# Kernel optimization log

Measured on AMD Instinct MI355X. Metric: run time of the kernel, lower is better.

The kernel has to match this reference:

```python
"""One inference step of a single-layer hybrid decoder trunk (parallel gated branches).

Each layer: u = RMSNorm(x); one combined input projection of u is split into
  - RG-LRU branch (width D_RNN): width-4 causal depthwise conv -> RG-LRU recurrence, times SiLU gate path
  - multi-scale causal pooling branch (width D_POOL, 4 channel groups, trailing windows 2/4/8/16):
    (trailing mean - token) -> per-group linear map -> per-channel scale, times SiLU gate path
  - memory cross-attention branch (4 heads x 256) into 256 memory tokens, times SiLU gate path
  - three per-channel merge gates (D_MODEL each).
Each branch is projected to D_MODEL by its row block of w_branch, the three are merged by
sigmoid gates, then one output projection w_out, then RMSNorm (sandwich post-norm), added to x.

Inputs:
  x_prompt (BATCH, SEQ, D_MODEL), x_sample (DEC_BATCH, DEC_SEQ, D_MODEL),
  mem_prompt (BATCH, N_MEM, D_MODEL),
  state_rglru_h (DEPTH, DEC_BATCH, D_RNN), state_conv (DEPTH, DEC_BATCH, CONV_W-1, D_RNN),
  state_pool (DEPTH, DEC_BATCH, POOL_HIST, D_POOL),
  cache_mem_k / cache_mem_v (DEPTH, DEC_BATCH, N_MEM, N_XHEADS, XHEAD_DIM), then weights.
Returns the tuple:
  (y_prompt (BATCH, SEQ, D_MODEL), y_sample (DEC_BATCH, DEC_SEQ, D_MODEL),
   new_h_prompt (DEPTH, BATCH, D_RNN), new_conv_prompt (DEPTH, BATCH, CONV_W-1, D_RNN),
   new_pool_prompt (DEPTH, BATCH, POOL_HIST, D_POOL),
   mem_k_prompt (DEPTH, BATCH, N_MEM, N_XHEADS, XHEAD_DIM), mem_v_prompt (same),
   new_h_sample (DEPTH, DEC_BATCH, D_RNN), new_conv_sample (DEPTH, DEC_BATCH, CONV_W-1, D_RNN),
   new_pool_sample (DEPTH, DEC_BATCH, POOL_HIST, D_POOL))
"""
import jax, jax.numpy as jnp
from jax import lax

D_MODEL = 2048
BATCH = 4
SEQ = 2048
DEPTH = 1
DEC_BATCH = 128
DEC_SEQ = 1
PAST_LEN = 16384

D_RNN = D_MODEL // 2
N_RNN_BLOCKS = 8
RNN_BLOCK = D_RNN // N_RNN_BLOCKS
CONV_W = 4
LRU_C = 8.0
D_POOL = D_MODEL // 2
POOL_WINDOWS = (2, 4, 8, 16)
N_POOL_GROUPS = len(POOL_WINDOWS)
POOL_GROUP = D_POOL // N_POOL_GROUPS
POOL_HIST = max(POOL_WINDOWS) - 1
N_MEM = 256
N_XHEADS = 4
XHEAD_DIM = D_MODEL // 8
D_X = N_XHEADS * XHEAD_DIM
N_BRANCH = 3
D_MIX = D_RNN + D_POOL + D_X
D_IN = 2 * D_MIX + N_BRANCH * D_MODEL
EPS = 1e-6


def rmsnorm(x, g):
    xf = x.astype(jnp.float32)
    y = xf * lax.rsqrt(jnp.mean(xf * xf, axis=-1, keepdims=True) + EPS)
    return (y * g.astype(jnp.float32)).astype(x.dtype)


def causal_conv(x, buf, w, b):
    L = x.shape[1]
    ext = jnp.concatenate([buf.astype(x.dtype), x], axis=1)
    out = b + sum(w[k] * ext[:, k:k + L] for k in range(CONV_W))
    return out, ext[:, -(CONV_W - 1):]


def rg_lru(x, h0, w_a, b_a, w_x, b_x, lam):
    B, L, _ = x.shape
    xb = x.reshape(B, L, N_RNN_BLOCKS, RNN_BLOCK)
    r = jax.nn.sigmoid((jnp.einsum('blnd,nde->blne', xb, w_a).reshape(B, L, D_RNN) + b_a).astype(jnp.float32))
    i = jax.nn.sigmoid((jnp.einsum('blnd,nde->blne', xb, w_x).reshape(B, L, D_RNN) + b_x).astype(jnp.float32))
    log_a = -LRU_C * r * jax.nn.softplus(-lam.astype(jnp.float32))
    a = jnp.exp(log_a)
    mult = jnp.sqrt(-jnp.expm1(2.0 * log_a))
    bterm = mult * i * x.astype(jnp.float32)
    bterm = bterm.at[:, 0].add(a[:, 0] * h0.astype(jnp.float32))

    def combine(lhs, rhs):
        a1, b1 = lhs
        a2, b2 = rhs
        return a1 * a2, a2 * b1 + b2

    _, h = lax.associative_scan(combine, (a, bterm), axis=1)
    return h.astype(x.dtype), h[:, -1].astype(x.dtype)


def pool_mix(x, hist, pos, w_pool, pool_scale):
    L = x.shape[1]
    ext = jnp.concatenate([hist.astype(jnp.float32), x.astype(jnp.float32)], axis=1)
    cs = jnp.concatenate([jnp.zeros_like(ext[:, :1]), jnp.cumsum(ext, axis=1)], axis=1)
    end = cs[:, POOL_HIST + 1:POOL_HIST + 1 + L]
    xf = x.astype(jnp.float32)
    outs = []
    for g, w in enumerate(POOL_WINDOWS):
        c0, c1 = g * POOL_GROUP, (g + 1) * POOL_GROUP
        start = cs[:, POOL_HIST + 1 - w:POOL_HIST + 1 - w + L, c0:c1]
        cnt = jnp.minimum(pos + 1, w).astype(jnp.float32)[None, :, None]
        d = (end[..., c0:c1] - start) / cnt - xf[..., c0:c1]
        outs.append(jnp.einsum('bld,de->ble', d, w_pool[g].astype(jnp.float32)))
    out = jnp.concatenate(outs, axis=-1) * pool_scale.astype(jnp.float32)
    return out.astype(x.dtype), ext[:, -POOL_HIST:].astype(x.dtype)


def mem_kv(mem, g_mem, w_kv):
    B, M, _ = mem.shape
    kv = rmsnorm(mem, g_mem) @ w_kv
    k, v = jnp.split(kv, 2, axis=-1)
    return k.reshape(B, M, N_XHEADS, XHEAD_DIM), v.reshape(B, M, N_XHEADS, XHEAD_DIM)


def cross_attn(q, k, v):
    B, L = q.shape[:2]
    s = jnp.einsum('blhd,bmhd->bhlm', q, k).astype(jnp.float32) * (XHEAD_DIM ** -0.5)
    p = jax.nn.softmax(s, axis=-1)
    o = jnp.einsum('bhlm,bmhd->blhd', p.astype(v.dtype), v)
    return o.reshape(B, L, D_X)


def layer(x, pos, conv_buf, h0, pool_hist, mem_k, mem_v, g_pre, w_in, conv_w, conv_b,
          w_rg_a, b_rg_a, w_rg_x, b_rg_x, lru_lambda, w_pool, pool_scale, w_branch, w_out, g_post):
    B, L, _ = x.shape
    u = rmsnorm(x, g_pre)
    z = u @ w_in
    cuts = [D_RNN, 2 * D_RNN, 2 * D_RNN + D_POOL, 2 * D_RNN + 2 * D_POOL,
            2 * D_RNN + 2 * D_POOL + D_X, 2 * D_MIX]
    xr, gr, xp, gp, q, gx, gates = jnp.split(z, cuts, axis=-1)
    xr_c, new_conv = causal_conv(xr, conv_buf, conv_w, conv_b)
    h, h_last = rg_lru(xr_c, h0, w_rg_a, b_rg_a, w_rg_x, b_rg_x, lru_lambda)
    o_r = h * jax.nn.silu(gr)
    o_p, new_hist = pool_mix(xp, pool_hist, pos, w_pool, pool_scale)
    o_p = o_p * jax.nn.silu(gp)
    o_x = cross_attn(q.reshape(B, L, N_XHEADS, XHEAD_DIM), mem_k, mem_v) * jax.nn.silu(gx)
    y_r = o_r @ w_branch[:D_RNN]
    y_p = o_p @ w_branch[D_RNN:D_RNN + D_POOL]
    y_x = o_x @ w_branch[D_RNN + D_POOL:]
    gs = jax.nn.sigmoid(gates.astype(jnp.float32)).reshape(B, L, N_BRANCH, D_MODEL).astype(x.dtype)
    merged = gs[:, :, 0] * y_r + gs[:, :, 1] * y_p + gs[:, :, 2] * y_x
    out = merged @ w_out
    return x + rmsnorm(out, g_post), new_conv, h_last, new_hist


def setup_inputs(seed: int = 0) -> dict:
    key = jax.random.key(seed)
    ks = jax.random.split(key, 32)
    f32 = jnp.float32

    def nrm(k, shape, scale):
        return jax.random.normal(k, shape, f32) * scale

    a0 = jax.random.uniform(ks[12], (DEPTH, D_RNN), f32, 0.9, 0.999) ** (1.0 / LRU_C)
    return {
        'x_prompt': nrm(ks[0], (BATCH, SEQ, D_MODEL), 1.0),
        'x_sample': nrm(ks[1], (DEC_BATCH, DEC_SEQ, D_MODEL), 1.0),
        'mem_prompt': nrm(ks[2], (BATCH, N_MEM, D_MODEL), 1.0),
        'state_rglru_h': nrm(ks[3], (DEPTH, DEC_BATCH, D_RNN), 0.5),
        'state_conv': nrm(ks[4], (DEPTH, DEC_BATCH, CONV_W - 1, D_RNN), 1.0),
        'state_pool': nrm(ks[5], (DEPTH, DEC_BATCH, POOL_HIST, D_POOL), 1.0),
        'cache_mem_k': nrm(ks[6], (DEPTH, DEC_BATCH, N_MEM, N_XHEADS, XHEAD_DIM), 1.0),
        'cache_mem_v': nrm(ks[7], (DEPTH, DEC_BATCH, N_MEM, N_XHEADS, XHEAD_DIM), 1.0),
        'g_pre': 1.0 + nrm(ks[8], (DEPTH, D_MODEL), 0.05),
        'w_in': nrm(ks[9], (DEPTH, D_MODEL, D_IN), D_MODEL ** -0.5),
        'conv_w': nrm(ks[10], (DEPTH, CONV_W, D_RNN), CONV_W ** -0.5),
        'conv_b': nrm(ks[11], (DEPTH, D_RNN), 0.02),
        'w_rg_a': nrm(ks[13], (DEPTH, N_RNN_BLOCKS, RNN_BLOCK, RNN_BLOCK), RNN_BLOCK ** -0.5),
        'b_rg_a': nrm(ks[14], (DEPTH, D_RNN), 0.02),
        'w_rg_x': nrm(ks[15], (DEPTH, N_RNN_BLOCKS, RNN_BLOCK, RNN_BLOCK), RNN_BLOCK ** -0.5),
        'b_rg_x': nrm(ks[16], (DEPTH, D_RNN), 0.02),
        'lru_lambda': jnp.log(a0) - jnp.log1p(-a0),
        'w_pool': nrm(ks[17], (DEPTH, N_POOL_GROUPS, POOL_GROUP, POOL_GROUP), POOL_GROUP ** -0.5),
        'pool_scale': 1.0 + nrm(ks[18], (DEPTH, D_POOL), 0.05),
        'g_mem': 1.0 + nrm(ks[19], (DEPTH, D_MODEL), 0.05),
        'w_kv': nrm(ks[20], (DEPTH, D_MODEL, 2 * D_X), D_MODEL ** -0.5),
        'w_branch': nrm(ks[21], (DEPTH, D_MIX, D_MODEL), (D_MIX // N_BRANCH) ** -0.5),
        'w_out': nrm(ks[22], (DEPTH, D_MODEL, D_MODEL), D_MODEL ** -0.5),
        'g_post': 1.0 + nrm(ks[23], (DEPTH, D_MODEL), 0.05),
    }


def reference(x_prompt, x_sample, mem_prompt, state_rglru_h, state_conv, state_pool,
              cache_mem_k, cache_mem_v, g_pre, w_in, conv_w, conv_b, w_rg_a, b_rg_a,
              w_rg_x, b_rg_x, lru_lambda, w_pool, pool_scale, g_mem, w_kv, w_branch,
              w_out, g_post):
    B, S, _ = x_prompt.shape
    pos_p = jnp.arange(S, dtype=jnp.int32)
    pos_s = PAST_LEN + jnp.arange(x_sample.shape[1], dtype=jnp.int32)
    yp, ys = x_prompt, x_sample
    hp_l, cp_l, pp_l, mk_l, mv_l, hs_l, cs_l, ps_l = [], [], [], [], [], [], [], []
    for l in range(DEPTH):
        lw = (g_pre[l], w_in[l], conv_w[l], conv_b[l], w_rg_a[l], b_rg_a[l], w_rg_x[l],
              b_rg_x[l], lru_lambda[l], w_pool[l], pool_scale[l], w_branch[l], w_out[l], g_post[l])
        mk, mv = mem_kv(mem_prompt, g_mem[l], w_kv[l])
        zc = jnp.zeros((B, CONV_W - 1, D_RNN), yp.dtype)
        zh = jnp.zeros((B, D_RNN), yp.dtype)
        zp = jnp.zeros((B, POOL_HIST, D_POOL), yp.dtype)
        yp, c_p, h_p, p_p = layer(yp, pos_p, zc, zh, zp, mk, mv, *lw)
        ys, c_s, h_s, p_s = layer(ys, pos_s, state_conv[l], state_rglru_h[l], state_pool[l],
                                  cache_mem_k[l], cache_mem_v[l], *lw)
        hp_l.append(h_p); cp_l.append(c_p); pp_l.append(p_p); mk_l.append(mk); mv_l.append(mv)
        hs_l.append(h_s); cs_l.append(c_s); ps_l.append(p_s)
    new_h_prompt = jnp.stack(hp_l)
    new_conv_prompt = jnp.stack(cp_l)
    new_pool_prompt = jnp.stack(pp_l)
    mem_k_prompt = jnp.stack(mk_l)
    mem_v_prompt = jnp.stack(mv_l)
    new_h_sample = jnp.stack(hs_l)
    new_conv_sample = jnp.stack(cs_l)
    new_pool_sample = jnp.stack(ps_l)
    return (yp, ys, new_h_prompt, new_conv_prompt, new_pool_prompt, mem_k_prompt, mem_v_prompt,
            new_h_sample, new_conv_sample, new_pool_sample)
```

## Files before the change

kernel.hip:

```cpp
#include <hip/hip_runtime.h>
#include <hip/hip_cooperative_groups.h>
#include <cstdio>
#include <cstdint>
namespace cg = cooperative_groups;

#define LAS __attribute__((address_space(3)))
typedef unsigned short bf16_t;
typedef short bf16x8 __attribute__((ext_vector_type(8)));
typedef short bf16x4 __attribute__((ext_vector_type(4)));
typedef float f32x4 __attribute__((ext_vector_type(4)));
typedef float f32x2 __attribute__((ext_vector_type(2)));
typedef unsigned u32x4 __attribute__((ext_vector_type(4)));
typedef unsigned u32x2 __attribute__((ext_vector_type(2)));

#ifndef MK_N_LAUNCHES
#define MK_N_LAUNCHES 1
#endif
#ifndef CG_SEAM_MASK
#define CG_SEAM_MASK 0
#endif
#define USE_CG_SEAM(k) (((CG_SEAM_MASK) >> (k)) & 1)
#ifndef PROBE_REPEAT
#define PROBE_REPEAT -1
#endif

constexpr int DM = 2048, NBATCH = 4, SEQ = 2048, NS = 128;
constexpr int MP = NBATCH * SEQ;
constexpr int MTOT = MP + NS;
constexpr int MPAD = 8448;
constexpr int DIN = 12288, DMIX = 3072, NMEM = 256;
constexpr int ZC_XR = 0, ZC_GR = 1024, ZC_XP = 2048, ZC_GP = 3072, ZC_Q = 4096, ZC_GX = 5120, ZC_GT = 6144;
constexpr float EPS = 1e-6f;
constexpr float LOG2E = 1.4426950408889634f;

constexpr size_t OFF_Y = 0;
constexpr size_t OFF_NHP = 17039360, OFF_NCP = 17043456, OFF_NPP = 17055744, OFF_MEMK = 17117184, OFF_MEMV = 18165760;
constexpr size_t OFF_NHS = 19214336, OFF_NCS = 19345408, OFF_NPS = 19738624, OUT_TOTAL = 21704704;

constexpr size_t MiB = 1u << 20;
constexpr size_t WS_CTL = 0, WS_WINT = 1 * MiB, WS_WKVT = 49 * MiB, WS_WBT = 57 * MiB, WS_WOT = 69 * MiB, WS_WRGT = 77 * MiB, WS_WPT = 77 * MiB + 512 * 1024;
constexpr size_t WS_U = 78 * MiB, WS_MEMN = 111 * MiB, WS_KB = 115 * MiB, WS_VT = 117 * MiB, WS_Z = 119 * MiB, WS_OALL = 317 * MiB, WS_PART = 367 * MiB;
constexpr size_t WS_MERGED = 433 * MiB, WS_OUTB = 466 * MiB, WS_END = 500 * MiB;
constexpr size_t WS_GR = WS_CTL + 256 * 1024;
constexpr size_t CTL_ZERO_BYTES = 65536;
constexpr int LDS_BYTES = 147456;
constexpr int LDS_MISC_OFF = 147200;

struct Params {
    const float* x_prompt; const float* x_sample; const float* mem; const float* st_h; const float* st_conv; const float* st_pool;
    const float* cache_k; const float* cache_v; const float* g_pre; const float* w_in; const float* conv_w; const float* conv_b;
    const float* w_rg_a; const float* b_rg_a; const float* w_rg_x; const float* b_rg_x; const float* lam; const float* w_pool;
    const float* pool_scale; const float* g_mem; const float* w_kv; const float* w_branch; const float* w_out; const float* g_post;
    float* out; unsigned char* ws; int ph_lo, ph_hi;
};

__device__ __forceinline__ unsigned f2bf(float f) { unsigned u = __builtin_bit_cast(unsigned, f); return (u + 0x7fffu + ((u >> 16) & 1u)) >> 16; }
__device__ __forceinline__ unsigned pk2(float lo, float hi) { unsigned r; asm volatile("v_cvt_pk_bf16_f32 %0, %1, %2" : "=v"(r) : "v"(lo), "v"(hi)); return r; }
__device__ __forceinline__ float bf_lo(unsigned u) { return __builtin_bit_cast(float, u << 16); }
__device__ __forceinline__ float bf_hi(unsigned u) { return __builtin_bit_cast(float, u & 0xffff0000u); }
__device__ __forceinline__ float bf2f(bf16_t b) { return __builtin_bit_cast(float, ((unsigned)b) << 16); }
__device__ __forceinline__ unsigned cvt_pk_bf16(float lo, float hi) { unsigned r; asm volatile("v_cvt_pk_bf16_f32 %0, %1, %2" : "=v"(r) : "v"(lo), "v"(hi)); return r; }
__device__ __forceinline__ float wave_sum(float v) {
#pragma unroll
    for (int o = 1; o < 64; o <<= 1) v += __shfl_xor(v, o);
    return v;
}
__device__ __forceinline__ float wave_max(float v) {
#pragma unroll
    for (int o = 1; o < 64; o <<= 1) v = fmaxf(v, __shfl_xor(v, o));
    return v;
}
__device__ __forceinline__ float sigmoid_f(float x) { return __builtin_amdgcn_rcpf(1.0f + __builtin_amdgcn_exp2f(-x * LOG2E)); }
__device__ __forceinline__ float silu_f(float x) { return x * sigmoid_f(x); }


#define XB_TMO      128
#define XB_XCNT(j)  (256  + 64 * (j))
#define XB_XSUB(j)  (1280 + 64 * (j))
#define XB_XGEN(j)  (2304 + 64 * (j))
#define XB_TOP      3328
#define XB_TOPGEN   3392
#define XCD_BAR_WORDS 3456
#define XB_SPIN_CAP (1u << 18)
__device__ __forceinline__ unsigned xb_ld(unsigned* p)              { return __hip_atomic_load(p, __ATOMIC_RELAXED, __HIP_MEMORY_SCOPE_AGENT); }
__device__ __forceinline__ unsigned xb_add(unsigned* p, unsigned v) { return __hip_atomic_fetch_add(p, v, __ATOMIC_RELAXED, __HIP_MEMORY_SCOPE_AGENT); }
__device__ __forceinline__ unsigned xb_xcc_id() { return (unsigned)__builtin_amdgcn_s_getreg((3 << 11) | 20) & 0xFu; }
#define XB_SPIN(cond, bar) do { unsigned _sp = 0; while (cond) { __builtin_amdgcn_s_sleep(1); \
    if ((++_sp & 255u) == 0u) { if (xb_ld(&(bar)[XB_TMO])) break; if (_sp > XB_SPIN_CAP) { atomicAdd(&(bar)[XB_TMO], 1u); break; } } } } while (0)
struct XcdBarrier { unsigned* bar; unsigned x; volatile LAS unsigned* st; };
__device__ __forceinline__ XcdBarrier xcd_barrier_post(unsigned* bar, volatile LAS unsigned* st) {
    XcdBarrier b; b.bar = bar; b.x = xb_xcc_id(); b.st = st;
    if (threadIdx.x == 0) (void)xb_add(&bar[XB_XCNT(b.x)], 1u);
    return b;
}
__device__ __forceinline__ void xcd_barrier_complete(unsigned* bar, unsigned x, unsigned& nloc, unsigned& nx) {
    const unsigned G = gridDim.x * gridDim.y * gridDim.z;
    unsigned sum, cnt, mine, sp = 0u;
    for (;;) {
        sum = 0u; cnt = 0u; mine = 0u;
#pragma unroll
        for (unsigned j = 0; j < 16; ++j) { const unsigned c = xb_ld(&bar[XB_XCNT(j)]); sum += c; cnt += (c > 0u) ? 1u : 0u; mine = (j == x) ? c : mine; }
        if (sum == G) break;
        __builtin_amdgcn_s_sleep(1);
        if ((++sp & 255u) == 0u) { if (xb_ld(&bar[XB_TMO])) break; if (sp > XB_SPIN_CAP) { atomicAdd(&bar[XB_TMO], 1u); break; } }
    }
    nloc = mine > 0u ? mine : 1u; nx = cnt > 0u ? cnt : 1u;
}
__device__ __forceinline__ void xcd_barrier(const XcdBarrier& b) {
    asm volatile("s_waitcnt vmcnt(0)" ::: "memory");
    __syncthreads();
    if (threadIdx.x == 0) {
        unsigned* bar = b.bar;
        __builtin_amdgcn_s_waitcnt(0);
        unsigned nloc = b.st[0], nx = b.st[1];
        if (nloc == 0u) { xcd_barrier_complete(bar, b.x, nloc, nx); b.st[0] = nloc; b.st[1] = nx; }
        const unsigned old = xb_add(&bar[XB_XSUB(b.x)], 1u);
        const unsigned gen = old / nloc;
        if (old + 1u == (gen + 1u) * nloc) {
            __builtin_amdgcn_fence(__ATOMIC_RELEASE, "agent");
            asm volatile("s_waitcnt vmcnt(0)" ::: "memory");
            const unsigned og = xb_add(&bar[XB_TOP], 1u);
            const unsigned tg = og / nx;
            if (og + 1u == (tg + 1u) * nx) xb_add(&bar[XB_TOPGEN], 1u);
            else XB_SPIN(xb_ld(&bar[XB_TOPGEN]) == tg, bar);
            __builtin_amdgcn_fence(__ATOMIC_ACQUIRE, "agent");
            xb_add(&bar[XB_XGEN(b.x)], 1u);
            asm volatile("s_waitcnt vmcnt(0)" ::: "memory");
        } else {
            XB_SPIN(xb_ld(&bar[XB_XGEN(b.x)]) == gen, bar);
            __builtin_amdgcn_fence(__ATOMIC_ACQUIRE, "agent");
            asm volatile("s_waitcnt vmcnt(0)" ::: "memory");
        }
    }
    __syncthreads();
}

namespace pg8 {
constexpr int BM = 256, BK = 64, HALF = 128, HTB = HALF * BK * 2, STAGE_BYTES = 8 * HTB, NXCD = 8, WGM = 4;
__device__ __forceinline__ int lds_byte(int r, int c) { const int st = (r >> 4) * 2 + (c >> 5), rr = r & 15, cc = c & 31, ob = rr * 64 + cc * 2; return st * 1024 + (ob ^ (((ob >> 9) & 1) << 5)); }
__device__ __forceinline__ void stage_rc(int b, int& R, int& C) { const int st = b / 1024, sb = b % 1024, swz = sb ^ (((sb >> 9) & 1) << 5); R = (st >> 1) * 16 + swz / 64; C = (st & 1) * 32 + (swz % 64) / 2; }
__device__ __forceinline__ int perm32(int rho) { const int n = rho >> 4, i = rho & 15; return 8 * (i >> 2) + 4 * n + (i & 3); }

struct Unit { const char* A; const char* B; int pm, pn, kind, aux, nt, half, ks, grp; };
struct TileOrder {
    int nM, nN, nwg;
    __device__ __forceinline__ void init(int nM_, int nN_) { nM = nM_; nN = nN_; nwg = nM_ * nN_; }
    __device__ __forceinline__ void map(int L, int& pm, int& pn) const {
        int wgid = L; { const int q = nwg / NXCD, r = nwg % NXCD, xcd = wgid % NXCD, off = wgid / NXCD; wgid = (xcd < r ? xcd * (q + 1) : r * (q + 1) + (xcd - r) * q) + off; }
        const int nig = WGM * nN, gid = wgid / nig, fm = gid * WGM, gsz = (nM - fm) < WGM ? (nM - fm) : WGM;
        pm = fm + ((wgid % nig) % gsz); pn = (wgid % nig) / gsz;
    }
};

template <class Epi, class Sched>
__device__ __forceinline__ void gemm_phase(LAS unsigned char* lds, const int lda, const int ldb, const Sched& S, const Epi& E) {
    const int tid = threadIdx.x, wid = __builtin_amdgcn_readfirstlane(tid >> 6), lane = tid & 63, wr = wid >> 2, wc = wid & 3, fr = lane & 15, fq = lane >> 4;
    unsigned voffA[2], voffB[2];
#pragma unroll
    for (int i = 0; i < 2; ++i) { int R, C; stage_rc(tid * 16 + i * 8192, R, C); const int Rb = (R & ~31) + perm32(R & 31);
        voffA[i] = (unsigned)(R * lda + C) * 2u; voffB[i] = (unsigned)(Rb * ldb + C) * 2u; }
    const size_t kstep = (size_t)(BK * 2);
    const size_t hstepA = (size_t)HALF * lda * 2, hstepB = (size_t)HALF * ldb * 2;
    const unsigned ldsw = (unsigned)wid * 1024u;
    const int aoff = lds_byte(wr * 64 + fr, fq * 8), boff = lds_byte(wc * 32 + fr, fq * 8);
#define PG8_SA(b, h) (((b) * 2 + (h)) * HTB)
#define PG8_SB(b, h) ((4 + (b) * 2 + (h)) * HTB)
#define PG8_STAGE(bufoff, gbase, voff) do { _Pragma("unroll") for (int _i = 0; _i < 2; ++_i) \
        __builtin_amdgcn_global_load_lds((const unsigned*)((const char*)(gbase) + (voff)[_i]), (LAS unsigned*)(lds + (bufoff) + ldsw + _i * 8192), 16, 0, 0); } while (0)
#define PG8_LDA(dst, b, h) do { _Pragma("unroll") for (int m = 0; m < 4; ++m) _Pragma("unroll") for (int k = 0; k < 2; ++k) dst[m][k] = *(const LAS bf16x8*)(lds + PG8_SA(b, h) + aoff + m * 2048 + k * 1024); } while (0)
#define PG8_LDB(dst, b, h) do { _Pragma("unroll") for (int n = 0; n < 2; ++n) _Pragma("unroll") for (int k = 0; k < 2; ++k) dst[n][k] = *(const LAS bf16x8*)(lds + PG8_SB(b, h) + boff + n * 2048 + k * 1024); } while (0)
#define PG8_MMA(ai, bj, At, Bt) do { __builtin_amdgcn_s_setprio(1); _Pragma("unroll") for (int m = 0; m < 4; ++m) _Pragma("unroll") for (int n = 0; n < 2; ++n) _Pragma("unroll") for (int k = 0; k < 2; ++k) \
        acc[ai][bj][m][n] = __builtin_amdgcn_mfma_f32_16x16x32_bf16(Bt[n][k], At[m][k], acc[ai][bj][m][n], 0, 0, 0); __builtin_amdgcn_s_setprio(0); } while (0)
#define PG8_WAIT_V(n) asm volatile("s_waitcnt vmcnt(" #n ")" ::: "memory")
#define PG8_WAIT_L(n) asm volatile("s_waitcnt lgkmcnt(" #n ")" ::: "memory")
#define PG8_BAR __builtin_amdgcn_s_barrier()
#define PG8_SCHED __builtin_amdgcn_sched_barrier(0)
    Unit cur, nxt; int ui = 0;
    if (!S.next(0, cur)) return;
    f32x4 acc[2][2][4][2];
#pragma unroll
    for (int a = 0; a < 2; ++a)
#pragma unroll
        for (int b = 0; b < 2; ++b)
#pragma unroll
            for (int m = 0; m < 4; ++m)
#pragma unroll
                for (int n = 0; n < 2; ++n) acc[a][b][m][n] = (f32x4){0.f, 0.f, 0.f, 0.f};
    bf16x8 At[4][2], B0[2][2], B1[2][2];
    const char* cA = cur.A; const char* cB = cur.B;
    PG8_STAGE(PG8_SB(0, 0), cB, voffB); PG8_STAGE(PG8_SB(0, 1), cB + hstepB, voffB); PG8_STAGE(PG8_SA(0, 0), cA, voffA); PG8_STAGE(PG8_SA(0, 1), cA + hstepA, voffA);
    if (wr == 1) PG8_BAR;
    PG8_WAIT_V(2); PG8_BAR;
    PG8_STAGE(PG8_SB(1, 0), cB + kstep, voffB); PG8_STAGE(PG8_SA(1, 0), cA + kstep, voffA); PG8_STAGE(PG8_SB(1, 1), cB + hstepB + kstep, voffB);
    PG8_WAIT_V(6); PG8_BAR;
    for (;;) {
        const bool has_next = S.next(ui + 1, nxt);
        const char* nA = has_next ? nxt.A : cA; const char* nB = has_next ? nxt.B : cB;
        const int nt = cur.nt; const bool full = (cur.half == 0);
        for (int t = 0; t < nt; t += 2) {
            const bool last = (t == nt - 2);
            if (last && has_next) S.a_ready(nxt);
            const char* a1 = cA + (size_t)(t + 1) * kstep;
            const char* a2 = last ? nA : cA + (size_t)(t + 2) * kstep; const char* b2 = last ? nB : cB + (size_t)(t + 2) * kstep;
            const char* a3 = a2 + kstep; const char* b3 = b2 + kstep;
            PG8_LDB(B0, 0, 0); PG8_LDB(B1, 0, 1); PG8_SCHED; PG8_LDA(At, 0, 0); PG8_STAGE(PG8_SA(1, 1), a1 + hstepA, voffA);
            PG8_WAIT_V(8); PG8_WAIT_L(0); PG8_BAR; PG8_MMA(0, 0, At, B0); PG8_MMA(0, 1, At, B1); PG8_BAR; PG8_SCHED;
            PG8_LDA(At, 0, 1); PG8_STAGE(PG8_SB(0, 0), b2, voffB); PG8_STAGE(PG8_SB(0, 1), b2 + hstepB, voffB); PG8_STAGE(PG8_SA(0, 0), a2, voffA);
            PG8_WAIT_V(8); PG8_WAIT_L(0); PG8_BAR; if (full) { PG8_MMA(1, 0, At, B0); PG8_MMA(1, 1, At, B1); } PG8_BAR; PG8_SCHED;
            PG8_LDB(B0, 1, 0); PG8_LDB(B1, 1, 1); PG8_SCHED; PG8_LDA(At, 1, 0); PG8_STAGE(PG8_SA(0, 1), a2 + hstepA, voffA);
            PG8_WAIT_V(8); PG8_WAIT_L(0); PG8_BAR; PG8_MMA(0, 0, At, B0); PG8_MMA(0, 1, At, B1); PG8_BAR; PG8_SCHED;
            PG8_LDA(At, 1, 1); PG8_STAGE(PG8_SB(1, 0), b3, voffB); PG8_STAGE(PG8_SB(1, 1), b3 + hstepB, voffB); PG8_STAGE(PG8_SA(1, 0), a3, voffA);
            PG8_WAIT_V(8); PG8_WAIT_L(0); PG8_BAR; if (full) { PG8_MMA(1, 0, At, B0); PG8_MMA(1, 1, At, B1); } PG8_BAR; PG8_SCHED;
        }
        if (wr == 0) PG8_BAR;
        E(acc, cur, wr, wc, fr, fq);
        if (!has_next) break;
#pragma unroll
        for (int a = 0; a < 2; ++a)
#pragma unroll
            for (int b = 0; b < 2; ++b)
#pragma unroll
                for (int m = 0; m < 4; ++m)
#pragma unroll
                    for (int n = 0; n < 2; ++n) acc[a][b][m][n] = (f32x4){0.f, 0.f, 0.f, 0.f};
        cur = nxt; cA = nA; cB = nB; ++ui;
        if (wr == 1) PG8_BAR;
    }
    PG8_WAIT_V(0);
    PG8_BAR;
#undef PG8_SA
#undef PG8_SB
#undef PG8_STAGE
#undef PG8_LDA
#undef PG8_LDB
#undef PG8_MMA
#undef PG8_WAIT_V
#undef PG8_WAIT_L
#undef PG8_BAR
#undef PG8_SCHED
}
}

constexpr int SLAB_FLOATS = 32 * 512 * 4;
constexpr int CW_CNT = 4096;
constexpr int CNT_P1S = 0, CNT_P1KV = 48, CNT_P3S = 80, CNT_P4S = 88;
constexpr int CW_DONE4 = 10240;
constexpr int CW_DONE = 13312;
template <int NSL, bool HALF, int KS>
__device__ __forceinline__ unsigned share_body(f32x4 (&acc)[2][2][4][2], const float* slabs, int tid) {
    unsigned mask = 0;
    const f32x4* p0 = (const f32x4*)slabs + tid;
#pragma unroll
    for (int c = 0; c < (HALF ? 8 : 16); ++c) { if (c % NSL != KS) continue;
        const int ai = c >> 3, bj = (c >> 2) & 1, m = c & 3; mask |= 1u << c;
#pragma unroll
        for (int s = 0; s < NSL; ++s) { if (s == KS) continue;
            acc[ai][bj][m][0] += p0[(size_t)s * (SLAB_FLOATS / 4) + (size_t)(c * 2 + 0) * 512]; acc[ai][bj][m][1] += p0[(size_t)s * (SLAB_FLOATS / 4) + (size_t)(c * 2 + 1) * 512]; }
        asm volatile("" ::: "memory"); }
    return mask;
}
template <int NSL, bool HALF>
__device__ __forceinline__ unsigned splitk_share(f32x4 (&acc)[2][2][4][2], float* slabs, int ks, unsigned* cnt, volatile LAS unsigned* misc) {
    int tid_ = threadIdx.x; asm volatile("" : "+v"(tid_));
    const int tid = tid_;
    {
      const unsigned long long pa = (unsigned long long)(slabs + (size_t)ks * SLAB_FLOATS);
      const unsigned plo = __builtin_amdgcn_readfirstlane((unsigned)pa), phi = __builtin_amdgcn_readfirstlane((unsigned)(pa >> 32));
      const __amdgpu_buffer_rsrc_t rs = __builtin_amdgcn_make_buffer_rsrc((void*)(((unsigned long long)phi << 32) | plo), (short)0, SLAB_FLOATS * 4, 0x00020000);
#pragma unroll
      for (int ai = 0; ai < (HALF ? 1 : 2); ++ai)
#pragma unroll
          for (int bj = 0; bj < 2; ++bj)
#pragma unroll
              for (int m = 0; m < 4; ++m)
#pragma unroll
                  for (int n = 0; n < 2; ++n) __builtin_amdgcn_raw_buffer_store_b128(__builtin_bit_cast(u32x4, acc[ai][bj][m][n]), rs, (unsigned)tid * 16u, ((((ai * 2 + bj) * 4 + m) * 2 + n) * 512) * 16, 16); }
    asm volatile("s_waitcnt vmcnt(0)" ::: "memory");
    __syncthreads();
    if (tid == 0) {
        (void)__hip_atomic_fetch_add(cnt, 1u, __ATOMIC_RELAXED, __HIP_MEMORY_SCOPE_AGENT);
        unsigned spins = 0;
        if (ks < (HALF ? 8 : 16))
        while (__hip_atomic_load(cnt, __ATOMIC_RELAXED, __HIP_MEMORY_SCOPE_AGENT) < (unsigned)NSL) { __builtin_amdgcn_s_sleep(2); if (++spins > (1u << 21)) break; }
        __builtin_amdgcn_fence(__ATOMIC_ACQUIRE, "agent"); asm volatile("s_waitcnt vmcnt(0)" ::: "memory");
    }
    __syncthreads();
    unsigned mask = 0;
    if (NSL >= 1 && ks == 0) mask = share_body<NSL, HALF, 0>(acc, slabs, tid);
    if (NSL >= 2 && ks == 1) mask = share_body<NSL, HALF, (NSL >= 2 ? 1 : 0)>(acc, slabs, tid);
    if (NSL >= 3 && ks == 2) mask = share_body<NSL, HALF, (NSL >= 3 ? 2 : 0)>(acc, slabs, tid);
    if (NSL >= 4 && ks == 3) mask = share_body<NSL, HALF, (NSL >= 4 ? 3 : 0)>(acc, slabs, tid);
    if (NSL >= 5 && ks == 4) mask = share_body<NSL, HALF, (NSL >= 5 ? 4 : 0)>(acc, slabs, tid);
    if (NSL >= 6 && ks == 5) mask = share_body<NSL, HALF, (NSL >= 6 ? 5 : 0)>(acc, slabs, tid);
    if (NSL >= 7 && ks == 6) mask = share_body<NSL, HALF, (NSL >= 7 ? 6 : 0)>(acc, slabs, tid);
    if (NSL >= 8 && ks == 7) mask = share_body<NSL, HALF, (NSL >= 8 ? 7 : 0)>(acc, slabs, tid);
    return mask;
}

__device__ __forceinline__ void publish_count(unsigned* ctr) {
    asm volatile("s_waitcnt vmcnt(0)" ::: "memory"); __syncthreads();
    if (threadIdx.x == 0) { __builtin_amdgcn_fence(__ATOMIC_RELEASE, "agent"); asm volatile("s_waitcnt vmcnt(0)" ::: "memory"); __hip_atomic_fetch_add(ctr, 1u, __ATOMIC_RELAXED, __HIP_MEMORY_SCOPE_AGENT); }
}
__device__ __forceinline__ void publish_count_wt(unsigned* ctr) {
    asm volatile("s_waitcnt vmcnt(0)" ::: "memory"); __syncthreads();
    if (threadIdx.x == 0) __hip_atomic_fetch_add(ctr, 1u, __ATOMIC_RELAXED, __HIP_MEMORY_SCOPE_AGENT);
}
__device__ __forceinline__ void poll_count(unsigned* ctr, unsigned need) {
    unsigned spins = 0;
    while (__hip_atomic_load(ctr, __ATOMIC_RELAXED, __HIP_MEMORY_SCOPE_AGENT) < need) { __builtin_amdgcn_s_sleep(4); if (++spins > (1u << 21)) break; }
    __builtin_amdgcn_fence(__ATOMIC_ACQUIRE, "agent"); asm volatile("s_waitcnt vmcnt(0)" ::: "memory");
}

__device__ __forceinline__ bf16_t* gate_frag_ptr(bf16_t* Z, int pm, int colbase, int f) {
    const int tid = threadIdx.x;
    return Z + (size_t)(pm * 256 + 16 * f + (tid >> 5)) * DIN + colbase + (tid & 31) * 8;
}
struct SchedP1 {
    int mode; int G, c; pg8::TileOrder to; const char* U; const char* WinT; const char* MEMN; const char* WkvT;
    __device__ __forceinline__ void a_ready(const pg8::Unit&) const {}
    __device__ __forceinline__ bool next(int i, pg8::Unit& u) const {
        const int L = i * G + c;
        int e;
        if (mode == 1) e = L;
        else { if (L < 32 * 48) { int pm, pn; to.map(L, pm, pn); u.A = U + (size_t)pm * 256 * 2048 * 2; u.B = WinT + (size_t)pn * 256 * 2048 * 2; u.pm = pm; u.pn = pn; u.kind = 0; u.nt = 32; u.half = 0; u.ks = 0; u.grp = 0; return true; }
            if (mode == 0) return false;
            e = L - 32 * 48; }
        if (e >= 80) return false;
        u.nt = 32; u.ks = 0; u.grp = 0;
        if (e < 32) { const int pm = e & 3, pn = e >> 2;
            u.A = MEMN + (size_t)pm * 256 * 2048 * 2; u.B = WkvT + (size_t)pn * 256 * 2048 * 2; u.pm = pm; u.pn = pn; u.kind = 2; u.half = 0; }
        else { const int t = e - 32;
            u.A = U + (size_t)32 * 256 * 2048 * 2; u.B = WinT + (size_t)t * 256 * 2048 * 2; u.pm = 32; u.pn = t; u.kind = 1; u.half = 1; }
        return true;
    }
};
template <bool EXTRA>
struct EpiP1T {
    bf16_t* Z; float* out; bf16_t* KB; bf16_t* VT; float* slabs; unsigned* cnt; volatile LAS unsigned* misc; unsigned* done;
    __device__ __forceinline__ void publish(int which) const {
        asm volatile("s_waitcnt vmcnt(0)" ::: "memory"); __syncthreads();
        if (threadIdx.x == 0) { __builtin_amdgcn_fence(__ATOMIC_RELEASE, "agent"); asm volatile("s_waitcnt vmcnt(0)" ::: "memory"); __hip_atomic_fetch_add(done + 64 * which, 1u, __ATOMIC_RELAXED, __HIP_MEMORY_SCOPE_AGENT); }
    }
    __device__ __forceinline__ void operator()(f32x4 (&acc)[2][2][4][2], const pg8::Unit& u, int wr, int wc, int fr, int fq) const {
        const int row0 = u.pm * 256 + wr * 64 + fr, col0 = u.pn * 256 + wc * 32 + 8 * fq;
        unsigned cm = 0xffffu;

        if (!EXTRA || u.kind != 2) {
            const int seg = u.pn >> 2;
            const int act = (seg >= 6) ? 2 : ((seg & 1) ? 1 : 0);
#pragma unroll
            for (int ai = 0; ai < 2; ++ai) { if (ai == 1 && u.half) break;
#pragma unroll
                for (int m = 0; m < 4; ++m) { bf16_t* rowp = Z + (size_t)(row0 + ai * 128 + m * 16) * DIN + col0;
#pragma unroll
                    for (int bj = 0; bj < 2; ++bj) { if (EXTRA && !((cm >> ((ai * 2 + bj) * 4 + m)) & 1u)) continue;
                        f32x4 v0 = acc[ai][bj][m][0], v1 = acc[ai][bj][m][1];
                        if (act == 1) {
#pragma unroll
                            for (int j = 0; j < 4; ++j) { v0[j] = silu_f(v0[j]); v1[j] = silu_f(v1[j]); } }
                        else if (act == 2) {
#pragma unroll
                            for (int j = 0; j < 4; ++j) { v0[j] = sigmoid_f(v0[j]); v1[j] = sigmoid_f(v1[j]); } }
                        u32x4 w; w.x = cvt_pk_bf16(v0[0], v0[1]); w.y = cvt_pk_bf16(v0[2], v0[3]); w.z = cvt_pk_bf16(v1[0], v1[1]); w.w = cvt_pk_bf16(v1[2], v1[3]);
                        bf16_t* dst = rowp + bj * 128;
                        if (!EXTRA && act == 2) dst = gate_frag_ptr(Z, u.pm, u.pn * 256, (ai * 4 + m) * 2 + bj);
                        __builtin_nontemporal_store(w, (u32x4*)dst); } } }
            if (EXTRA) publish(1);
        } else {
            const bool isV = u.pn >= 4;
            const int c0 = isV ? col0 - 1024 : col0;
            float* ob = out + (isV ? OFF_MEMV : OFF_MEMK);
#pragma unroll
            for (int ai = 0; ai < 2; ++ai)
#pragma unroll
                for (int m = 0; m < 4; ++m) { const int row = row0 + ai * 128 + m * 16;
#pragma unroll
                    for (int bj = 0; bj < 2; ++bj) { if (!((cm >> ((ai * 2 + bj) * 4 + m)) & 1u)) continue;
                        const f32x4 v0 = acc[ai][bj][m][0], v1 = acc[ai][bj][m][1]; const int col = c0 + bj * 128;
                        __builtin_nontemporal_store(v0, (f32x4*)(ob + (size_t)row * 1024 + col)); __builtin_nontemporal_store(v1, (f32x4*)(ob + (size_t)row * 1024 + col + 4));
                        if (!isV) { u32x4 w; w.x = cvt_pk_bf16(v0[0], v0[1]); w.y = cvt_pk_bf16(v0[2], v0[3]); w.z = cvt_pk_bf16(v1[0], v1[1]); w.w = cvt_pk_bf16(v1[2], v1[3]);
                            *(u32x4*)(KB + (size_t)row * 1024 + col) = w; }
                        else {
#pragma unroll
                            for (int j = 0; j < 4; ++j) { VT[(size_t)(col + j) * 1024 + row] = (bf16_t)f2bf(v0[j]); VT[(size_t)(col + 4 + j) * 1024 + row] = (bf16_t)f2bf(v1[j]); } } } }
            publish(0);
        }
    }
};
__device__ __forceinline__ void wait_done(unsigned* done) {
    if (threadIdx.x == 0) { unsigned spins = 0;
        while (__hip_atomic_load(done, __ATOMIC_RELAXED, __HIP_MEMORY_SCOPE_AGENT) < 32u || __hip_atomic_load(done + 64, __ATOMIC_RELAXED, __HIP_MEMORY_SCOPE_AGENT) < 48u) { __builtin_amdgcn_s_sleep(8); if (++spins > (1u << 21)) break; }
        __builtin_amdgcn_fence(__ATOMIC_ACQUIRE, "agent"); asm volatile("s_waitcnt vmcnt(0)" ::: "memory"); }
    __syncthreads();
}
struct SchedP3 {
    int G, c; pg8::TileOrder to; const char* OALL; const char* WbT;
    __device__ __forceinline__ void a_ready(const pg8::Unit&) const {}
    __device__ __forceinline__ bool next(int i, pg8::Unit& u) const {
        const int nmine = (32 * 8 - c + G - 1) / G;
        int e = 96;
        if (G == 256) {
            int qm, qn; to.map(c, qm, qn);
            if (qm < 12) { if (i == 0) e = qm * 8 + qn; else i -= 1; }
        }
        if (e >= 96 && i < 3 * nmine) { const int ti = i / 3, j = i - 3 * ti; const int L = ti * G + c;
            int pm, pn; to.map(L, pm, pn);
            u.A = OALL + ((size_t)pm * 256 * DMIX + (size_t)j * 1024) * 2; u.B = WbT + ((size_t)pn * 256 * DMIX + (size_t)j * 1024) * 2; u.pm = pm; u.pn = pn; u.kind = 0; u.aux = j; u.nt = 16; u.half = 0; u.ks = 0; u.grp = 0; return true; }
        if (G != 256) e = (i - 3 * nmine) * G + c;
        if (e >= 96) return false;
        const int pn = e / 12, r = e - 12 * pn, j = r >> 2, k4 = r & 3;
        u.A = OALL + ((size_t)32 * 256 * DMIX + (size_t)j * 1024 + (size_t)k4 * 256) * 2; u.B = WbT + ((size_t)pn * 256 * DMIX + (size_t)j * 1024 + (size_t)k4 * 256) * 2;
        u.pm = 32; u.pn = pn; u.kind = 1; u.aux = j; u.nt = 4; u.half = 1; u.ks = r; u.grp = pn; return true;
    }
};
struct EpiP3 {
    const bf16_t* Z; bf16_t* PART; bf16_t* MERGED; float* slabs; unsigned* cnt; volatile LAS unsigned* misc; unsigned* done3;
    __device__ __forceinline__ void operator()(f32x4 (&acc)[2][2][4][2], const pg8::Unit& u, int wr, int wc, int fr, int fq) const {
        const int row0 = u.pm * 256 + wr * 64 + fr, col0 = u.pn * 256 + wc * 32 + 8 * fq, j = u.aux;
        if (u.kind == 0) {
            const __amdgpu_buffer_rsrc_t mrs = __builtin_amdgcn_make_buffer_rsrc((void*)MERGED, (short)0, (int)((size_t)MPAD * DM * 2), 0x00020000);
#pragma unroll
            for (int ai = 0; ai < 2; ++ai) {
                u32x4 g[4][2], pp[4][2];
#pragma unroll
                for (int m = 0; m < 4; ++m)
#pragma unroll
                    for (int bj = 0; bj < 2; ++bj) g[m][bj] = __builtin_nontemporal_load((const u32x4*)gate_frag_ptr((bf16_t*)Z, u.pm, ZC_GT + j * DM + u.pn * 256, (ai * 4 + m) * 2 + bj));
#pragma unroll
                for (int m = 0; m < 4; ++m)
#pragma unroll
                    for (int bj = 0; bj < 2; ++bj) { pp[m][bj] = (u32x4){0u, 0u, 0u, 0u}; if (j > 0) pp[m][bj] = *(const u32x4*)(PART + ((size_t)((u.pm * 8 + u.pn) * 16 + (ai * 4 + m) * 2 + bj) * 512 + threadIdx.x) * 8); }
#pragma unroll
                for (int m = 0; m < 4; ++m) { const size_t row = (size_t)(row0 + ai * 128 + m * 16);
#pragma unroll
                    for (int bj = 0; bj < 2; ++bj) { const int col = col0 + bj * 128;
                        const u32x4 gg = g[m][bj], q = pp[m][bj];
                        f32x4 p0 = (f32x4){bf_lo(q.x), bf_hi(q.x), bf_lo(q.y), bf_hi(q.y)}, p1 = (f32x4){bf_lo(q.z), bf_hi(q.z), bf_lo(q.w), bf_hi(q.w)};
                        const f32x4 a0 = acc[ai][bj][m][0], a1 = acc[ai][bj][m][1];
                        p0[0] += bf_lo(gg.x) * a0[0]; p0[1] += bf_hi(gg.x) * a0[1]; p0[2] += bf_lo(gg.y) * a0[2]; p0[3] += bf_hi(gg.y) * a0[3];
                        p1[0] += bf_lo(gg.z) * a1[0]; p1[1] += bf_hi(gg.z) * a1[1]; p1[2] += bf_lo(gg.w) * a1[2]; p1[3] += bf_hi(gg.w) * a1[3];
                        u32x4 w; w.x = cvt_pk_bf16(p0[0], p0[1]); w.y = cvt_pk_bf16(p0[2], p0[3]); w.z = cvt_pk_bf16(p1[0], p1[1]); w.w = cvt_pk_bf16(p1[2], p1[3]);
                        if (j < 2) *(u32x4*)(PART + ((size_t)((u.pm * 8 + u.pn) * 16 + (ai * 4 + m) * 2 + bj) * 512 + threadIdx.x) * 8) = w;
                        else __builtin_amdgcn_raw_buffer_store_b128(w, mrs, (unsigned)(row * DM + col) * 2u, 0, 16); } }
            }
            if (j == 2) publish_count_wt(done3 + 64 * u.pm);
        } else {
#pragma unroll
            for (int m = 0; m < 4; ++m) { const size_t row = (size_t)(row0 + m * 16);
#pragma unroll
                for (int bj = 0; bj < 2; ++bj) { const int col = col0 + bj * 128;
                    const u32x4 g = __builtin_nontemporal_load((const u32x4*)(Z + row * DIN + ZC_GT + j * DM + col));
                    f32x4& a0 = acc[0][bj][m][0]; f32x4& a1 = acc[0][bj][m][1];
                    a0[0] *= bf_lo(g.x); a0[1] *= bf_hi(g.x); a0[2] *= bf_lo(g.y); a0[3] *= bf_hi(g.y);
                    a1[0] *= bf_lo(g.z); a1[1] *= bf_hi(g.z); a1[2] *= bf_lo(g.w); a1[3] *= bf_hi(g.w); } }
            const __amdgpu_buffer_rsrc_t mrs2 = __builtin_amdgcn_make_buffer_rsrc((void*)MERGED, (short)0, (int)((size_t)MPAD * DM * 2), 0x00020000);
            const unsigned cm = splitk_share<12, true>(acc, slabs + (size_t)u.grp * 12 * SLAB_FLOATS, u.ks, cnt + 64 * u.grp, misc);
#pragma unroll
            for (int m = 0; m < 4; ++m) { const size_t row = (size_t)(row0 + m * 16);
#pragma unroll
                for (int bj = 0; bj < 2; ++bj) { if (!((cm >> (bj * 4 + m)) & 1u)) continue;
                    const int col = col0 + bj * 128; const f32x4 p0 = acc[0][bj][m][0], p1 = acc[0][bj][m][1];
                    u32x4 w; w.x = cvt_pk_bf16(p0[0], p0[1]); w.y = cvt_pk_bf16(p0[2], p0[3]); w.z = cvt_pk_bf16(p1[0], p1[1]); w.w = cvt_pk_bf16(p1[2], p1[3]);
                    __builtin_amdgcn_raw_buffer_store_b128(w, mrs2, (unsigned)(row * DM + col) * 2u, 0, 16); } }
            publish_count_wt(done3 + 64 * 32);
        }
    }
};
struct SchedP4 {
    int G, c; pg8::TileOrder to; const char* MERGED; const char* WoT; unsigned* done3;
    __device__ __forceinline__ bool next(int i, pg8::Unit& u) const {
        int e = -1;
        if (G == 256) {
            int qm, qn; to.map(c, qm, qn);
            if (qm >= 12 && qm < 16) { if (i == 0) e = (qm - 12) * 8 + qn; else i -= 1; }
        }
        const int L = i * G + c;
        if (e < 0 && L < 32 * 8) { int pm, pn; to.map(L, pm, pn);
            u.A = MERGED + (size_t)pm * 256 * DM * 2; u.B = WoT + (size_t)pn * 256 * DM * 2; u.pm = pm; u.pn = pn; u.kind = 0; u.aux = 0; u.nt = 32; u.half = 0; u.ks = 0; u.grp = 0; return true; }
        if (G != 256) e = L - 32 * 8 - 48;
        if (e < 0 || e >= 32) return false;
        const int pn = e >> 2, ks = e & 3;
        u.A = MERGED + ((size_t)32 * 256 * DM + (size_t)ks * 512) * 2; u.B = WoT + ((size_t)pn * 256 * DM + (size_t)ks * 512) * 2; u.pm = 32; u.pn = pn; u.kind = 1; u.aux = 0; u.nt = 8; u.half = 1; u.ks = ks; u.grp = pn; return true;
    }
    __device__ __forceinline__ void a_ready(const pg8::Unit& n) const {
        if (threadIdx.x == 0) poll_count(done3 + 64 * n.pm, n.kind == 0 ? 8u : 96u);
        asm volatile("" ::: "memory"); __builtin_amdgcn_s_barrier(); asm volatile("" ::: "memory");
    }
};
struct EpiP4 {
    bf16_t* OUTF; float* slabs; unsigned* cnt; volatile LAS unsigned* misc; unsigned* done4;
    __device__ __forceinline__ void operator()(f32x4 (&acc)[2][2][4][2], const pg8::Unit& u, int wr, int wc, int fr, int fq) const {
        const int row0 = u.pm * 256 + wr * 64 + fr, col0 = u.pn * 256 + wc * 32 + 8 * fq;
        const __amdgpu_buffer_rsrc_t ors = __builtin_amdgcn_make_buffer_rsrc((void*)OUTF, (short)0, (int)((size_t)MPAD * DM * 2), 0x00020000);
        unsigned cm = 0xffffu;
        if (u.kind != 0) cm = splitk_share<4, true>(acc, slabs + (size_t)u.grp * 4 * SLAB_FLOATS, u.ks, cnt + 64 * u.grp, misc);
#pragma unroll
        for (int ai = 0; ai < 2; ++ai) { if (ai == 1 && u.half) break;
#pragma unroll
            for (int m = 0; m < 4; ++m) { const unsigned ooff = (unsigned)((row0 + ai * 128 + m * 16) * DM + col0) * 2u;
#pragma unroll
                for (int bj = 0; bj < 2; ++bj) { if (!((cm >> ((ai * 2 + bj) * 4 + m)) & 1u)) continue;
                    const f32x4 v0 = acc[ai][bj][m][0], v1 = acc[ai][bj][m][1];
                    u32x4 w; w.x = cvt_pk_bf16(v0[0], v0[1]); w.y = cvt_pk_bf16(v0[2], v0[3]); w.z = cvt_pk_bf16(v1[0], v1[1]); w.w = cvt_pk_bf16(v1[2], v1[3]);
                    __builtin_amdgcn_raw_buffer_store_b128(w, ors, ooff, bj * 256, 16); } } }
        publish_count_wt(done4 + 64 * u.pm);
    }
};

__device__ __forceinline__ void p0_transpose_item(const float* W, int N, bf16_t* WT, int ldt, LAS float* scr, int kb, int nb, int lane) {
    const int k0 = 64 * kb, n0 = 64 * nb;
    f32x4 v[16];
#pragma unroll
    for (int i = 0; i < 16; ++i) { const int idx = lane + 64 * i; v[i] = __builtin_nontemporal_load((const f32x4*)(W + (size_t)(k0 + (idx >> 4)) * N + n0 + 4 * (idx & 15))); }
#pragma unroll
    for (int i = 0; i < 16; ++i) { const int idx = lane + 64 * i, kr = idx >> 4; *(LAS f32x4*)(scr + kr * 68 + ((4 * (idx & 15)) ^ (((kr >> 3) & 3) << 3))) = v[i]; }
    asm volatile("s_waitcnt lgkmcnt(0)" ::: "memory");
    const int c = lane & 7;
#pragma unroll
    for (int j = 0; j < 8; ++j) { const int n = (lane >> 3) + 8 * j; const LAS float* s = scr + (8 * c) * 68 + (n ^ ((c & 3) << 3));
        u32x4 o; o.x = pk2(s[0 * 68], s[1 * 68]); o.y = pk2(s[2 * 68], s[3 * 68]); o.z = pk2(s[4 * 68], s[5 * 68]); o.w = pk2(s[6 * 68], s[7 * 68]);
        *(u32x4*)(WT + (size_t)(n0 + n) * ldt + k0 + 8 * c) = o; }
    asm volatile("s_waitcnt lgkmcnt(0)" ::: "memory");
}
__device__ __forceinline__ void rms_row_to_bf16(const float* xrow, const float* g, bf16_t* orow, int lane) {
    const f32x4* xr = (const f32x4*)xrow + lane; const f32x4* gr = (const f32x4*)g + lane;
    f32x4 v[8]; float s = 0.f;
#pragma unroll
    for (int j = 0; j < 8; ++j) { v[j] = __builtin_nontemporal_load(xr + 64 * j); s += (v[j].x * v[j].x + v[j].y * v[j].y) + (v[j].z * v[j].z + v[j].w * v[j].w); }
    const float rs = 1.0f / sqrtf(wave_sum(s) * (1.0f / DM) + EPS);
    u32x2* o8 = (u32x2*)orow + lane;
#pragma unroll
    for (int j = 0; j < 8; ++j) { const f32x4 gg = gr[64 * j]; u32x2 w; w.x = pk2(v[j].x * rs * gg.x, v[j].y * rs * gg.y); w.y = pk2(v[j].z * rs * gg.z, v[j].w * rs * gg.w); o8[64 * j] = w; }
}
__device__ __forceinline__ void p0_prologue(const Params& P, LAS unsigned char* lds, int G, int wave, int lane) {
    LAS float* scr = (LAS float*)(lds + wave * 17408);
    const int gw = blockIdx.x * 8 + wave, NGW = G * 8;
    bf16_t* WinT = (bf16_t*)(P.ws + WS_WINT); bf16_t* WkvT = (bf16_t*)(P.ws + WS_WKVT);
    bf16_t* WrgT = (bf16_t*)(P.ws + WS_WRGT); bf16_t* WpT = (bf16_t*)(P.ws + WS_WPT);
    constexpr int I_WIN = 32 * 192, I_WKV = 32 * 32, I_RG = 2 * 8 * 4, I_WP = 4 * 16;
    constexpr int NITEMS = I_WIN + I_WKV + I_RG + I_WP;
    for (int it = gw; it < NITEMS; it += NGW) {
        int r = it;
        if (r < I_WIN) { p0_transpose_item(P.w_in, DIN, WinT, 2048, scr, r / 192, r % 192, lane); continue; } r -= I_WIN;
        if (r < I_WKV) { p0_transpose_item(P.w_kv, 2048, WkvT, 2048, scr, r / 32, r % 32, lane); continue; } r -= I_WKV;
        if (r < I_RG) { const int gate = r >> 5, blk = (r >> 2) & 7, sub = r & 3;
            p0_transpose_item((gate ? P.w_rg_x : P.w_rg_a) + blk * 16384, 128, WrgT + (size_t)(gate * 8 + blk) * 16384, 128, scr, sub >> 1, sub & 1, lane); continue; } r -= I_RG;
        { const int grp = r >> 4, sub = r & 15;
            p0_transpose_item(P.w_pool + grp * 65536, 256, WpT + (size_t)grp * 65536, 256, scr, sub >> 2, sub & 3, lane); }
    }
    { unsigned long long* GR = (unsigned long long*)(P.ws + WS_GR); for (int i = blockIdx.x * 512 + threadIdx.x; i < 4 * 8 * 16 * 128; i += G * 512) GR[i] = ~0ull; }
    bf16_t* U = (bf16_t*)(P.ws + WS_U); bf16_t* MEMN = (bf16_t*)(P.ws + WS_MEMN);
    for (int m = gw; m < MPAD + 1024; m += NGW) {
        if (m < MP) rms_row_to_bf16(P.x_prompt + (size_t)m * DM, P.g_pre, U + (size_t)m * DM, lane);
        else if (m < MTOT) rms_row_to_bf16(P.x_sample + (size_t)(m - MP) * DM, P.g_pre, U + (size_t)m * DM, lane);
        else if (m < MPAD) { u32x2* o8 = (u32x2*)(U + (size_t)m * DM) + lane;
#pragma unroll
            for (int j = 0; j < 8; ++j) o8[64 * j] = (u32x2){0u, 0u}; }
        else rms_row_to_bf16(P.mem + (size_t)(m - MPAD) * DM, P.g_mem, MEMN + (size_t)(m - MPAD) * DM, lane);
    }
}

__device__ __forceinline__ void deferred_prep(const Params& P, LAS unsigned char* lds, int G, int wave, int lane) {
    const int first = (G == 256) ? 80 : 0, nw = G - first;
    if ((int)blockIdx.x < first) return;
    LAS float* scr = (LAS float*)(lds + wave * 17408);
    const int gw = ((int)blockIdx.x - first) * 8 + wave, NGW = nw * 8;
    bf16_t* WbT = (bf16_t*)(P.ws + WS_WBT); bf16_t* WoT = (bf16_t*)(P.ws + WS_WOT);
    constexpr int I_WB = 48 * 32, I_WO = 32 * 32;
    for (int it = gw; it < I_WB + I_WO; it += NGW) {
        if (it < I_WB) p0_transpose_item(P.w_branch, 2048, WbT, 3072, scr, it / 32, it % 32, lane);
        else { const int r = it - I_WB; p0_transpose_item(P.w_out, 2048, WoT, 2048, scr, r / 32, r % 32, lane); }
    }
    for (int r = gw; r < NS * 14 + NS * 2; r += NGW) {
        const float* src; float* dst;
        if (r < NS * 14) { const int s = r / 14, k = r - 14 * s; src = P.st_pool + ((size_t)s * 15 + k + 1) * 1024; dst = P.out + OFF_NPS + ((size_t)s * 15 + k) * 1024; }
        else { const int q = r - NS * 14, s = q >> 1, k = q & 1; src = P.st_conv + ((size_t)s * 3 + k + 1) * 1024; dst = P.out + OFF_NCS + ((size_t)s * 3 + k) * 1024; }
#pragma unroll
        for (int j = 0; j < 4; ++j) __builtin_nontemporal_store(__builtin_nontemporal_load((const f32x4*)src + 64 * j + lane), (f32x4*)dst + 64 * j + lane);
    }
}

__device__ __forceinline__ f32x2 ldz2(const bf16_t* p) { const unsigned u = *(const unsigned*)p; return (f32x2){bf_lo(u), bf_hi(u)}; }
__device__ __forceinline__ f32x2 lds2(const LAS unsigned char* p) { const unsigned u = *(const LAS unsigned*)p; return (f32x2){bf_lo(u), bf_hi(u)}; }
__device__ __forceinline__ u32x4 mul_bf16x8(u32x4 a, u32x4 b) {
    u32x4 o; o.x = pk2(bf_lo(a.x) * bf_lo(b.x), bf_hi(a.x) * bf_hi(b.x)); o.y = pk2(bf_lo(a.y) * bf_lo(b.y), bf_hi(a.y) * bf_hi(b.y));
    o.z = pk2(bf_lo(a.z) * bf_lo(b.z), bf_hi(a.z) * bf_hi(b.z)); o.w = pk2(bf_lo(a.w) * bf_lo(b.w), bf_hi(a.w) * bf_hi(b.w)); return o;
}
__device__ __forceinline__ float one_minus_sq(float x, float a) {
    const float p = -x * (1.0f + x * (0.5f + x * 0.16666667f));
    const float d = __builtin_fmaf(-a, a, 1.0f);
    return x > -0.01f ? p : d;
}
constexpr unsigned long long GR_EMPTY = ~0ull;

template <bool SAMPLE>
__device__ __forceinline__ void rglru_unit(const Params& P, LAS unsigned char* lds, int b, int n, int c) {
    constexpr int NMT = SAMPLE ? 2 : 16;
    constexpr int NROW = NMT * 16;
    int tid_ = threadIdx.x; asm volatile("" : "+v"(tid_));
    const int tid = tid_, wid = __builtin_amdgcn_readfirstlane(tid >> 6), lane = tid & 63, fr = lane & 15, fq = lane >> 4;
    const bf16_t* Z = (const bf16_t*)(P.ws + WS_Z); bf16_t* OALL = (bf16_t*)(P.ws + WS_OALL); const bf16_t* WrgT = (const bf16_t*)(P.ws + WS_WRGT);
    unsigned long long* GR = (unsigned long long*)(P.ws + WS_GR);
    constexpr int XS = 272;
    LAS unsigned char* XR = lds; LAS unsigned char* HO = lds; LAS unsigned char* XC = lds + 259 * XS;
    const int rowbase = SAMPLE ? MP + 32 * c : b * SEQ + c * 256;
    __syncthreads();
    if (!SAMPLE) {
        u32x4 xv[9];
#pragma unroll
        for (int i = 0; i < 9; ++i) { const int v = tid + 512 * i, row = v >> 4, cv = v & 15; int t = c * 256 - 3 + row; t = t < 0 ? 0 : (t > SEQ - 1 ? SEQ - 1 : t);
            xv[i] = __builtin_nontemporal_load((const u32x4*)(Z + (size_t)(b * SEQ + t) * DIN + ZC_XR + n * 128 + cv * 8)); }
#pragma unroll
        for (int i = 0; i < 9; ++i) { const int v = tid + 512 * i, row = v >> 4, cv = v & 15; const bool neg = (c * 256 - 3 + row) < 0;
            if (row < 259) *(LAS u32x4*)(XR + row * XS + cv * 16) = neg ? (u32x4){0u, 0u, 0u, 0u} : xv[i]; }
    }
    bf16x8 wa[4], wx[4];
    { const bf16_t* pa = WrgT + ((size_t)(0 * 8 + n) * 128 + 16 * wid + fr) * 128 + 8 * fq; const bf16_t* px = WrgT + ((size_t)(1 * 8 + n) * 128 + 16 * wid + fr) * 128 + 8 * fq;
#pragma unroll
      for (int ks = 0; ks < 4; ++ks) { wa[ks] = *(const bf16x8*)(pa + 32 * ks); wx[ks] = *(const bf16x8*)(px + 32 * ks); } }
    const int e = n * 128 + 16 * wid + fr;
    const float c8 = -8.0f * log1pf(expf(-P.lam[e]));
    const float nbaL = -P.b_rg_a[e] * LOG2E, nbxL = -P.b_rg_x[e] * LOG2E, c8L = c8 * LOG2E, c82 = 2.0f * c8;
    {
      const int cp = tid & 63, seg = tid >> 6, ch = n * 128 + 2 * cp;
      const f32x2 w0 = *(const f32x2*)(P.conv_w + 0 * 1024 + ch), w1 = *(const f32x2*)(P.conv_w + 1 * 1024 + ch), w2 = *(const f32x2*)(P.conv_w + 2 * 1024 + ch), w3 = *(const f32x2*)(P.conv_w + 3 * 1024 + ch);
      const f32x2 cb = *(const f32x2*)(P.conv_b + ch);
      if (!SAMPLE) {
          __syncthreads();
          const int r0 = 32 * seg;
          f32x2 x3 = lds2(XR + (r0 + 0) * XS + 4 * cp), x2 = lds2(XR + (r0 + 1) * XS + 4 * cp), x1 = lds2(XR + (r0 + 2) * XS + 4 * cp);
#pragma unroll 8
          for (int i = 0; i < 32; ++i) { const int t = c * 256 + r0 + i;
              const f32x2 x0 = lds2(XR + (r0 + i + 3) * XS + 4 * cp);
              const f32x2 xc = cb + w0 * x3 + w1 * x2 + w2 * x1 + w3 * x0;
              *(LAS unsigned*)(XC + (r0 + i) * XS + 4 * cp) = pk2(xc.x, xc.y);
              if (t >= SEQ - 3) *(f32x2*)(P.out + OFF_NCP + (size_t)(b * 3 + (t - (SEQ - 3))) * 1024 + ch) = x0;
              x3 = x2; x2 = x1; x1 = x0; }
      } else {
#pragma unroll
          for (int i = 0; i < 4; ++i) { const int sl = 4 * seg + i, s = 32 * c + sl;
              const f32x2 x3 = *(const f32x2*)(P.st_conv + (size_t)(s * 3 + 0) * 1024 + ch), x2 = *(const f32x2*)(P.st_conv + (size_t)(s * 3 + 1) * 1024 + ch), x1 = *(const f32x2*)(P.st_conv + (size_t)(s * 3 + 2) * 1024 + ch);
              const f32x2 x0 = ldz2(Z + (size_t)(MP + s) * DIN + ZC_XR + ch);
              const f32x2 xc = cb + w0 * x3 + w1 * x2 + w2 * x1 + w3 * x0;
              *(LAS unsigned*)(XC + sl * XS + 4 * cp) = pk2(xc.x, xc.y);
              *(f32x2*)(P.out + OFF_NCS + (size_t)(s * 3 + 2) * 1024 + ch) = x0; }
      } }
    __syncthreads();
    unsigned cumA[NMT][2], hloc[NMT][2];
    float Ac = 1.f, Hc = 0.f;
#pragma unroll
    for (int mt = 0; mt < NMT; ++mt) {
        f32x4 racc = (f32x4){0.f, 0.f, 0.f, 0.f}, iacc = racc;
#pragma unroll
        for (int ks = 0; ks < 4; ++ks) { const bf16x8 a = *(const LAS bf16x8*)(XC + (16 * mt + fr) * XS + (32 * ks + 8 * fq) * 2);
            racc = __builtin_amdgcn_mfma_f32_16x16x32_bf16(a, wa[ks], racc, 0, 0, 0); iacc = __builtin_amdgcn_mfma_f32_16x16x32_bf16(a, wx[ks], iacc, 0, 0, 0); }
        float av[4], bv[4];
#pragma unroll
        for (int j = 0; j < 4; ++j) { const int row = 16 * mt + 4 * fq + j;
            const float r = __builtin_amdgcn_rcpf(1.0f + __builtin_amdgcn_exp2f(__builtin_fmaf(racc[j], -LOG2E, nbaL)));
            const float ig = __builtin_amdgcn_rcpf(1.0f + __builtin_amdgcn_exp2f(__builtin_fmaf(iacc[j], -LOG2E, nbxL)));
            av[j] = __builtin_amdgcn_exp2f(c8L * r);
            const float mult = __builtin_amdgcn_sqrtf(one_minus_sq(c82 * r, av[j]));
            const float xcv = bf2f(*(const LAS bf16_t*)(XC + row * XS + (16 * wid + fr) * 2));
            bv[j] = mult * ig * xcv; }
        if (!SAMPLE) {
            float Pj[4], Qj[4]; float pp = 1.f, qq = 0.f;
#pragma unroll
            for (int j = 0; j < 4; ++j) { qq = av[j] * qq + bv[j]; pp = av[j] * pp; Pj[j] = pp; Qj[j] = qq; }
            float Arun = Ac, Hrun = Hc, Ain = 1.f, Hin = 0.f;
#pragma unroll
            for (int g = 0; g < 4; ++g) { const float pg = __shfl(pp, fr + 16 * g), qg = __shfl(qq, fr + 16 * g); if (g == fq) { Ain = Arun; Hin = Hrun; } Hrun = pg * Hrun + qg; Arun = pg * Arun; }
            Ac = Arun; Hc = Hrun;
            cumA[mt][0] = cvt_pk_bf16(Pj[0] * Ain, Pj[1] * Ain); cumA[mt][1] = cvt_pk_bf16(Pj[2] * Ain, Pj[3] * Ain);
            hloc[mt][0] = cvt_pk_bf16(Pj[0] * Hin + Qj[0], Pj[1] * Hin + Qj[1]); hloc[mt][1] = cvt_pk_bf16(Pj[2] * Hin + Qj[2], Pj[3] * Hin + Qj[3]);
        } else {
            const int s0 = 32 * c + 16 * mt + 4 * fq;
            float hv[4];
#pragma unroll
            for (int j = 0; j < 4; ++j) { const float h0 = P.st_h[(size_t)(s0 + j) * 1024 + e]; hv[j] = av[j] * h0 + bv[j]; P.out[OFF_NHS + (size_t)(s0 + j) * 1024 + e] = hv[j]; }
            cumA[mt][0] = 0u; cumA[mt][1] = 0u; hloc[mt][0] = cvt_pk_bf16(hv[0], hv[1]); hloc[mt][1] = cvt_pk_bf16(hv[2], hv[3]);
        }
    }
    u32x4 gg[NROW / 32];
#pragma unroll
    for (int i = 0; i < NROW / 32; ++i) { const int v = tid + 512 * i, row = v >> 4, cv = v & 15; gg[i] = __builtin_nontemporal_load((const u32x4*)(Z + (size_t)(rowbase + row) * DIN + ZC_GR + n * 128 + cv * 8)); }
    float carry = 0.f;
    if (!SAMPLE) {
        unsigned long long* gbase = GR + (size_t)((b * 8 + n) * 8) * 128 + 16 * wid + fr;
        if (fq == 0) __hip_atomic_store(gbase + (size_t)c * 128, ((unsigned long long)__builtin_bit_cast(unsigned, Hc) << 32) | (unsigned long long)__builtin_bit_cast(unsigned, Ac), __ATOMIC_RELAXED, __HIP_MEMORY_SCOPE_AGENT);
        if (c > 0) {
            unsigned long long g[7]; unsigned spins = 0;
            for (;;) { bool ok = true;
#pragma unroll
                for (int cc = 0; cc < 7; ++cc) { g[cc] = __hip_atomic_load(gbase + (size_t)cc * 128, __ATOMIC_RELAXED, __HIP_MEMORY_SCOPE_AGENT); }
#pragma unroll
                for (int cc = 0; cc < 7; ++cc) ok = ok && (cc >= c || g[cc] != GR_EMPTY);
                if (__all(ok) || ++spins > (1u << 20)) break;
                __builtin_amdgcn_s_sleep(2); }
#pragma unroll
            for (int cc = 0; cc < 7; ++cc) { const float ga = __builtin_bit_cast(float, (unsigned)g[cc]), gh = __builtin_bit_cast(float, (unsigned)(g[cc] >> 32)); const float nc = ga * carry + gh; carry = (cc < c) ? nc : carry; }
        }
        if (c == 7 && fq == 0) P.out[OFF_NHP + (size_t)b * 1024 + e] = Ac * carry + Hc;
    }
#pragma unroll
    for (int mt = 0; mt < NMT; ++mt)
#pragma unroll
        for (int j = 0; j < 4; ++j) { const int row = 16 * mt + 4 * fq + j;
            const unsigned ca = cumA[mt][j >> 1], hl = hloc[mt][j >> 1];
            const float h = ((j & 1) ? bf_hi(ca) : bf_lo(ca)) * carry + ((j & 1) ? bf_hi(hl) : bf_lo(hl));
            *(LAS bf16_t*)(HO + row * XS + (16 * wid + fr) * 2) = (bf16_t)f2bf(h); }
    __syncthreads();
    {
#pragma unroll
      for (int i = 0; i < NROW / 32; ++i) { const int v = tid + 512 * i, row = v >> 4, cv = v & 15;
          const u32x4 ho = *(const LAS u32x4*)(HO + row * XS + cv * 16);
          *(u32x4*)(OALL + (size_t)(rowbase + row) * DMIX + n * 128 + cv * 8) = mul_bf16x8(ho, gg[i]); } }
}

template <bool SAMPLE>
__device__ __forceinline__ void pool_unit(const Params& P, LAS unsigned char* lds, int b, int g, int blk) {
    int tid_ = threadIdx.x; asm volatile("" : "+v"(tid_));
    const int tid = tid_, wid = __builtin_amdgcn_readfirstlane(tid >> 6), lane = tid & 63, fr = lane & 15, fq = lane >> 4;
    const bf16_t* Z = (const bf16_t*)(P.ws + WS_Z); bf16_t* OALL = (bf16_t*)(P.ws + WS_OALL); const bf16_t* WpT = (const bf16_t*)(P.ws + WS_WPT);
    constexpr int DS = 528;
    LAS unsigned char* XP = lds; LAS unsigned char* OUT = lds; LAS unsigned char* D = lds + 144 * DS;
    const int W = 2 << g;
    const int rowbase = SAMPLE ? MP + 16 * blk : b * SEQ + blk * 128;
    const int nmt = SAMPLE ? 1 : 8;
    __syncthreads();
    if (!SAMPLE) {
        u32x4 xv[9];
#pragma unroll
        for (int i = 0; i < 9; ++i) { const int v = tid + 512 * i, row = v >> 5, cv = v & 31; int t = blk * 128 - 15 + row; t = t < 0 ? 0 : (t > SEQ - 1 ? SEQ - 1 : t);
            xv[i] = __builtin_nontemporal_load((const u32x4*)(Z + (size_t)(b * SEQ + t) * DIN + ZC_XP + g * 256 + cv * 8)); }
#pragma unroll
        for (int i = 0; i < 9; ++i) { const int v = tid + 512 * i, row = v >> 5, cv = v & 31; const bool neg = (blk * 128 - 15 + row) < 0;
            *(LAS u32x4*)(XP + row * DS + cv * 16) = neg ? (u32x4){0u, 0u, 0u, 0u} : xv[i]; }
        __syncthreads();
    }
    { const int cp = tid & 127, seg = tid >> 7, ch = g * 256 + 2 * cp;
      if (!SAMPLE) {
          const int r0 = 15 + 32 * seg;
          f32x2 s = (f32x2){0.f, 0.f};
          for (int k = 1; k < W; ++k) s += lds2(XP + (r0 - k) * DS + 4 * cp);
#pragma unroll 8
          for (int i = 0; i < 32; ++i) { const int t = blk * 128 + 32 * seg + i;
              const f32x2 x0 = lds2(XP + (r0 + i) * DS + 4 * cp); s += x0;
              const float inv = 1.0f / (float)((t + 1) < W ? (t + 1) : W);
              const f32x2 d = s * inv - x0;
              *(LAS unsigned*)(D + (32 * seg + i) * DS + 4 * cp) = pk2(d.x, d.y);
              s -= lds2(XP + (r0 + i - W + 1) * DS + 4 * cp);
              if (t >= SEQ - 15) *(f32x2*)(P.out + OFF_NPP + (size_t)(b * 15 + (t - (SEQ - 15))) * 1024 + ch) = x0; }
      } else {
          const float inv = 1.0f / (float)W;
#pragma unroll
          for (int i = 0; i < 4; ++i) { const int sl = seg + 4 * i, s_ = 16 * blk + sl;
              const f32x2 x0 = ldz2(Z + (size_t)(MP + s_) * DIN + ZC_XP + ch);
              const float* hp = P.st_pool + (size_t)s_ * 15 * 1024 + ch;
              f32x2 hv[15];
#pragma unroll
              for (int k = 1; k < 16; ++k) hv[k - 1] = *(const f32x2*)(hp + (size_t)(15 - k) * 1024);
              f32x2 s = x0;
#pragma unroll
              for (int k = 1; k < 16; ++k) { const f32x2 a = s + hv[k - 1]; s = (k < W) ? a : s; }
              *(f32x2*)(P.out + OFF_NPS + ((size_t)s_ * 15 + 14) * 1024 + ch) = x0;
              const f32x2 d = s * inv - x0;
              *(LAS unsigned*)(D + sl * DS + 4 * cp) = pk2(d.x, d.y); }
      } }
    __syncthreads();
    u32x4 ggp[SAMPLE ? 1 : 8];
#pragma unroll
    for (int i = 0; i < (SAMPLE ? 1 : 8); ++i) { const int v = tid + 512 * i, row = v >> 5, cv = v & 31;
        ggp[i] = __builtin_nontemporal_load((const u32x4*)(Z + (size_t)(rowbase + row) * DIN + ZC_GP + g * 256 + cv * 8)); }
    {
      bf16x8 bw[2][8];
#pragma unroll
      for (int nt = 0; nt < 2; ++nt) { const bf16_t* pw = WpT + ((size_t)g * 256 + 32 * wid + 16 * nt + fr) * 256 + 8 * fq;
#pragma unroll
          for (int ks = 0; ks < 8; ++ks) bw[nt][ks] = *(const bf16x8*)(pw + 32 * ks); }
      const float ps0 = P.pool_scale[g * 256 + 32 * wid + fr], ps1 = P.pool_scale[g * 256 + 32 * wid + 16 + fr];
#pragma unroll 2
      for (int mt = 0; mt < nmt; ++mt) {
          f32x4 a0 = (f32x4){0.f, 0.f, 0.f, 0.f}, a1 = a0;
#pragma unroll
          for (int ks = 0; ks < 8; ++ks) { const bf16x8 a = *(const LAS bf16x8*)(D + (16 * mt + fr) * DS + (32 * ks + 8 * fq) * 2);
              a0 = __builtin_amdgcn_mfma_f32_16x16x32_bf16(a, bw[0][ks], a0, 0, 0, 0); a1 = __builtin_amdgcn_mfma_f32_16x16x32_bf16(a, bw[1][ks], a1, 0, 0, 0); }
#pragma unroll
          for (int j = 0; j < 4; ++j) { const int row = 16 * mt + 4 * fq + j;
              *(LAS bf16_t*)(OUT + row * DS + (32 * wid + fr) * 2) = (bf16_t)f2bf(a0[j] * ps0); *(LAS bf16_t*)(OUT + row * DS + (32 * wid + 16 + fr) * 2) = (bf16_t)f2bf(a1[j] * ps1); }
      } }
    __syncthreads();
#pragma unroll
    for (int i = 0; i < (SAMPLE ? 1 : 8); ++i) { const int v = tid + 512 * i, row = v >> 5, cv = v & 31;
        const u32x4 ho = *(const LAS u32x4*)(OUT + row * DS + cv * 16);
        *(u32x4*)(OALL + (size_t)(rowbase + row) * DMIX + 1024 + g * 256 + cv * 8) = mul_bf16x8(ho, ggp[i]); }
}

__device__ __forceinline__ void attn_stage(LAS unsigned char* lds, const bf16_t* src  , int wid, int lane) {
#pragma unroll
    for (int i = 0; i < 16; ++i) { const int piece = wid * 16 + i, row = 2 * piece + (lane >> 5), p = lane & 31;
        __builtin_amdgcn_global_load_lds((const unsigned*)(src + (size_t)row * 1024 + ((p ^ (row & 15)) << 3)), (LAS unsigned*)(lds + piece * 1024), 16, 0, 0); }
}
__device__ __forceinline__ void attn_unit(const Params& P, LAS unsigned char* lds, int b, int h, int blk) {
    int tid_ = threadIdx.x; asm volatile("" : "+v"(tid_));
    const int tid = tid_, wid = __builtin_amdgcn_readfirstlane(tid >> 6), lane = tid & 63, fr = lane & 15, fq = lane >> 4;
    const bf16_t* Z = (const bf16_t*)(P.ws + WS_Z); bf16_t* OALL = (bf16_t*)(P.ws + WS_OALL); const bf16_t* KB = (const bf16_t*)(P.ws + WS_KB); const bf16_t* VT = (const bf16_t*)(P.ws + WS_VT);
    const int m0 = b * SEQ + blk * 128 + 16 * wid;
    __syncthreads();
    attn_stage(lds, KB + (size_t)(b * 256) * 1024 + h * 256, wid, lane);
    bf16x8 qf[8];
    { const bf16_t* qp = Z + (size_t)(m0 + fr) * DIN + ZC_Q + h * 256 + 8 * fq;
#pragma unroll
      for (int ks = 0; ks < 8; ++ks) qf[ks] = *(const bf16x8*)(qp + 32 * ks); }
    asm volatile("s_waitcnt vmcnt(0)" ::: "memory");
    __syncthreads();
    f32x4 st[16];
#pragma unroll
    for (int t = 0; t < 16; ++t) { f32x4 a = (f32x4){0.f, 0.f, 0.f, 0.f};
#pragma unroll
        for (int ks = 0; ks < 8; ++ks) { const bf16x8 kf = *(const LAS bf16x8*)(lds + (16 * t + fr) * 512 + (((4 * ks + fq) ^ fr) << 4)); a = __builtin_amdgcn_mfma_f32_16x16x32_bf16(kf, qf[ks], a, 0, 0, 0); }
        st[t] = a; }
    __syncthreads();
    attn_stage(lds, VT + (size_t)(h * 256) * 1024 + b * 256, wid, lane);
    float mx = -3.0e38f;
#pragma unroll
    for (int t = 0; t < 16; ++t) mx = fmaxf(mx, fmaxf(fmaxf(st[t][0], st[t][1]), fmaxf(st[t][2], st[t][3])));
    mx = fmaxf(mx, __shfl_xor(mx, 16)); mx = fmaxf(mx, __shfl_xor(mx, 32));
    const float sc = LOG2E * 0.0625f; float sum = 0.f;
#pragma unroll
    for (int t = 0; t < 16; ++t)
#pragma unroll
        for (int j = 0; j < 4; ++j) { const float p = __builtin_amdgcn_exp2f((st[t][j] - mx) * sc); st[t][j] = p; sum += p; }
    sum += __shfl_xor(sum, 16); sum += __shfl_xor(sum, 32);
    const float inv = 1.0f / sum;
    bf16x8 pf[8];
#pragma unroll
    for (int s = 0; s < 8; ++s) { u32x4 w; w.x = cvt_pk_bf16(st[2 * s][0], st[2 * s][1]); w.y = cvt_pk_bf16(st[2 * s][2], st[2 * s][3]); w.z = cvt_pk_bf16(st[2 * s + 1][0], st[2 * s + 1][1]); w.w = cvt_pk_bf16(st[2 * s + 1][2], st[2 * s + 1][3]);
        pf[s] = __builtin_bit_cast(bf16x8, w); }
    asm volatile("s_waitcnt vmcnt(0)" ::: "memory");
    __syncthreads();
    u32x4 gg[8];
#pragma unroll
    for (int i = 0; i < 8; ++i) { const int v = lane + 64 * i, row = v >> 5, cv = v & 31; gg[i] = __builtin_nontemporal_load((const u32x4*)(Z + (size_t)(m0 + row) * DIN + ZC_GX + h * 256 + cv * 8)); }
    u32x2 ov[16];
#pragma unroll
    for (int dt = 0; dt < 16; ++dt) { f32x4 a = (f32x4){0.f, 0.f, 0.f, 0.f};
#pragma unroll
        for (int s = 0; s < 8; ++s) { const LAS unsigned char* rp = lds + (16 * dt + fr) * 512 + 8 * (fq & 1);
            const u32x2 lo = *(const LAS u32x2*)(rp + (((4 * s + (fq >> 1)) ^ fr) << 4)), hi = *(const LAS u32x2*)(rp + (((4 * s + 2 + (fq >> 1)) ^ fr) << 4));
            const u32x4 w = (u32x4){lo.x, lo.y, hi.x, hi.y};
            a = __builtin_amdgcn_mfma_f32_16x16x32_bf16(__builtin_bit_cast(bf16x8, w), pf[s], a, 0, 0, 0); }
        ov[dt].x = pk2(a[0] * inv, a[1] * inv); ov[dt].y = pk2(a[2] * inv, a[3] * inv); }
    __syncthreads();
#pragma unroll
    for (int dt = 0; dt < 16; ++dt) *(LAS u32x2*)(lds + (16 * wid + fr) * 528 + (16 * dt + 4 * fq) * 2) = ov[dt];
    asm volatile("s_waitcnt lgkmcnt(0)" ::: "memory");
    {
#pragma unroll
      for (int i = 0; i < 8; ++i) { const int v = lane + 64 * i, row = v >> 5, cv = v & 31;
          const u32x4 ho = *(const LAS u32x4*)(lds + (16 * wid + row) * 528 + cv * 16);
          *(u32x4*)(OALL + (size_t)(m0 + row) * DMIX + 2048 + h * 256 + cv * 8) = mul_bf16x8(ho, gg[i]); } }
}

__device__ __forceinline__ void sattn_unit(const Params& P, LAS unsigned char* lds, int s, int h) {
    int tid_ = threadIdx.x; asm volatile("" : "+v"(tid_));
    const int tid = tid_, wid = __builtin_amdgcn_readfirstlane(tid >> 6), lane = tid & 63;
    const bf16_t* Z = (const bf16_t*)(P.ws + WS_Z); bf16_t* OALL = (bf16_t*)(P.ws + WS_OALL);
    LAS float* SC = (LAS float*)lds; LAS float* PS = SC + 256; LAS float* PO = PS + 256;
    __syncthreads();
    f32x4 q4;
    { const u32x2 qq = *(const u32x2*)(Z + (size_t)(MP + s) * DIN + ZC_Q + h * 256 + 4 * lane); q4 = (f32x4){bf_lo(qq.x), bf_hi(qq.x), bf_lo(qq.y), bf_hi(qq.y)}; }
    const float* kb = P.cache_k + ((size_t)(s * 256 + 32 * wid) * 4 + h) * 256 + 4 * lane;
    const float* vb = P.cache_v + ((size_t)(s * 256 + 32 * wid) * 4 + h) * 256 + 4 * lane;
    float mysc = 0.f;
    f32x4 v4[32];
    { f32x4 k4[32];
#pragma unroll
      for (int i = 0; i < 32; ++i) k4[i] = __builtin_nontemporal_load((const f32x4*)(kb + (size_t)i * 1024));
#pragma unroll
      for (int i = 0; i < 16; ++i) v4[i] = __builtin_nontemporal_load((const f32x4*)(vb + (size_t)i * 1024));
      float p[32];
#pragma unroll
      for (int i = 0; i < 32; ++i) p[i] = (k4[i].x * q4.x + k4[i].y * q4.y) + (k4[i].z * q4.z + k4[i].w * q4.w);
      float q16[16], q8[8], q4v[4], q2[2];
      { const bool hi = (lane & 32) != 0;
#pragma unroll
        for (int j = 0; j < 16; ++j) { const float send = hi ? p[j] : p[j + 16], keep = hi ? p[j + 16] : p[j]; q16[j] = keep + __shfl_xor(send, 32); } }
      { const bool hi = (lane & 16) != 0;
#pragma unroll
        for (int j = 0; j < 8; ++j) { const float send = hi ? q16[j] : q16[j + 8], keep = hi ? q16[j + 8] : q16[j]; q8[j] = keep + __shfl_xor(send, 16); } }
      { const bool hi = (lane & 8) != 0;
#pragma unroll
        for (int j = 0; j < 4; ++j) { const float send = hi ? q8[j] : q8[j + 4], keep = hi ? q8[j + 4] : q8[j]; q4v[j] = keep + __shfl_xor(send, 8); } }
      { const bool hi = (lane & 4) != 0;
#pragma unroll
        for (int j = 0; j < 2; ++j) { const float send = hi ? q4v[j] : q4v[j + 2], keep = hi ? q4v[j + 2] : q4v[j]; q2[j] = keep + __shfl_xor(send, 4); } }
      { const bool hi = (lane & 2) != 0; const float send = hi ? q2[0] : q2[1], keep = hi ? q2[1] : q2[0]; mysc = keep + __shfl_xor(send, 2); }
      mysc += __shfl_xor(mysc, 1); }
#pragma unroll
    for (int i = 16; i < 32; ++i) v4[i] = __builtin_nontemporal_load((const f32x4*)(vb + (size_t)i * 1024));
    if ((lane & 1) == 0) SC[32 * wid + (lane >> 1)] = mysc;
    __syncthreads();
    { float v[4]; float mx = -3.0e38f;
#pragma unroll
      for (int k = 0; k < 4; ++k) { v[k] = SC[lane + 64 * k]; mx = fmaxf(mx, v[k]); }
      mx = wave_max(mx); float sum = 0.f; const float sc = LOG2E * 0.0625f;
#pragma unroll
      for (int k = 0; k < 4; ++k) { v[k] = __builtin_amdgcn_exp2f((v[k] - mx) * sc); sum += v[k]; }
      sum = wave_sum(sum); const float inv = 1.0f / sum;
      if (wid == 0) {
#pragma unroll
          for (int k = 0; k < 4; ++k) PS[lane + 64 * k] = v[k] * inv; } }
    __syncthreads();
    { f32x4 a = (f32x4){0.f, 0.f, 0.f, 0.f};
#pragma unroll
      for (int i = 0; i < 32; ++i) { const float p = PS[32 * wid + i]; a += v4[i] * p; }
      *(LAS f32x4*)(PO + wid * 256 + 4 * lane) = a; }
    __syncthreads();
    if (tid < 256) { float o = 0.f;
#pragma unroll
        for (int w = 0; w < 8; ++w) o += PO[w * 256 + tid];
        const float gx = bf2f(Z[(size_t)(MP + s) * DIN + ZC_GX + h * 256 + tid]);
        OALL[(size_t)(MP + s) * DMIX + 2048 + h * 256 + tid] = (bf16_t)f2bf(o * gx); }
}

__device__ __forceinline__ void p5_rows(const Params& P, int m0, int mstep, int mend, int lane) {
    const bf16_t* OUTB = (const bf16_t*)(P.ws + WS_OUTB);
    for (int m = m0; m < mend; m += mstep) {
        const u32x4* orow = (const u32x4*)(OUTB + (size_t)m * DM) + lane;
        const f32x4* xrow = (const f32x4*)(m < MP ? P.x_prompt + (size_t)m * DM : P.x_sample + (size_t)(m - MP) * DM) + 2 * lane;
        const f32x4* gr = (const f32x4*)P.g_post + 2 * lane;
        u32x4 v[4]; f32x4 xa[4], xb[4]; float s = 0.f;
#pragma unroll
        for (int j = 0; j < 4; ++j) { v[j] = orow[64 * j]; xa[j] = xrow[128 * j]; xb[j] = xrow[128 * j + 1]; }
#pragma unroll
        for (int j = 0; j < 4; ++j) { const float a0 = bf_lo(v[j].x), a1 = bf_hi(v[j].x), a2 = bf_lo(v[j].y), a3 = bf_hi(v[j].y), a4 = bf_lo(v[j].z), a5 = bf_hi(v[j].z), a6 = bf_lo(v[j].w), a7 = bf_hi(v[j].w);
            s += ((a0 * a0 + a1 * a1) + (a2 * a2 + a3 * a3)) + ((a4 * a4 + a5 * a5) + (a6 * a6 + a7 * a7)); }
        const float rs = 1.0f / sqrtf(wave_sum(s) * (1.0f / DM) + EPS);
        f32x4* yrow = (f32x4*)(P.out + OFF_Y + (size_t)m * DM) + 2 * lane;
#pragma unroll
        for (int j = 0; j < 4; ++j) { const f32x4 g0 = gr[128 * j], g1 = gr[128 * j + 1];
            const f32x4 o0 = (f32x4){bf_lo(v[j].x), bf_hi(v[j].x), bf_lo(v[j].y), bf_hi(v[j].y)}, o1 = (f32x4){bf_lo(v[j].z), bf_hi(v[j].z), bf_lo(v[j].w), bf_hi(v[j].w)};
            yrow[128 * j] = xa[j] + o0 * rs * g0; yrow[128 * j + 1] = xb[j] + o1 * rs * g1; }
    }
}

__global__ void __launch_bounds__(512, 2) fwd_kernel(Params P) {
    extern __shared__ __attribute__((aligned(16))) unsigned char lds_raw[];
    LAS unsigned char* lds = (LAS unsigned char*)lds_raw;
    cg::grid_group grid = cg::this_grid();
    const int tid = threadIdx.x, lane = tid & 63, wave = __builtin_amdgcn_readfirstlane(tid >> 6);
    const int G = gridDim.x;
    const int lo = P.ph_lo, hi = P.ph_hi;
    volatile LAS unsigned* MISC = (volatile LAS unsigned*)(lds + LDS_MISC_OFF);
    if (tid < 16) MISC[tid] = 0u;
    __syncthreads();
    const XcdBarrier xbar = xcd_barrier_post((unsigned*)(P.ws + WS_CTL), MISC);
#define GSYNC(k) do { if (USE_CG_SEAM(k)) grid.sync(); else xcd_barrier(xbar); } while (0)
#define IN(k) (lo <= (k) && (k) < hi)
#define BOTH(k) (IN(k) && IN((k) + 1))
    if (IN(0)) { if (PROBE_REPEAT == 0) { p0_prologue(P, lds, G, wave, lane); GSYNC(9); } p0_prologue(P, lds, G, wave, lane); if (BOTH(0)) GSYNC(0); }
    if (IN(1)) {
        SchedP1 S; S.mode = 0; S.G = G; S.c = blockIdx.x; S.to.init(32, 48); S.U = (const char*)(P.ws + WS_U); S.WinT = (const char*)(P.ws + WS_WINT); S.MEMN = (const char*)(P.ws + WS_MEMN); S.WkvT = (const char*)(P.ws + WS_WKVT);
        EpiP1T<false> E; E.Z = (bf16_t*)(P.ws + WS_Z); E.out = P.out; E.KB = (bf16_t*)(P.ws + WS_KB); E.VT = (bf16_t*)(P.ws + WS_VT); E.slabs = (float*)(P.ws + WS_OALL); E.cnt = (unsigned*)(P.ws + WS_CTL) + CW_CNT + 64 * CNT_P1S; E.misc = MISC; E.done = (unsigned*)(P.ws + WS_CTL) + CW_DONE;
        if (PROBE_REPEAT == 1) { pg8::gemm_phase<EpiP1T<false>, SchedP1>(lds, 2048, 2048, S, E); GSYNC(9); }
        pg8::gemm_phase<EpiP1T<false>, SchedP1>(lds, 2048, 2048, S, E);
        if (BOTH(1)) GSYNC(9);
    }
    if (IN(2)) {
        constexpr int U_RGP = 256, U_RGS = 32, U_ATT = 256, U_PP = 256, U_PS = 32, U_SA = 512;
        constexpr int NU = U_RGP + U_RGS + U_ATT + U_PP + U_PS + U_SA;
        unsigned* done = (unsigned*)(P.ws + WS_CTL) + CW_DONE;
        { SchedP1 S; S.mode = 1; S.G = G; S.c = blockIdx.x; S.to.init(32, 48); S.U = (const char*)(P.ws + WS_U); S.WinT = (const char*)(P.ws + WS_WINT); S.MEMN = (const char*)(P.ws + WS_MEMN); S.WkvT = (const char*)(P.ws + WS_WKVT);
          EpiP1T<true> E; E.Z = (bf16_t*)(P.ws + WS_Z); E.out = P.out; E.KB = (bf16_t*)(P.ws + WS_KB); E.VT = (bf16_t*)(P.ws + WS_VT); E.slabs = (float*)(P.ws + WS_PART); E.cnt = (unsigned*)(P.ws + WS_CTL) + CW_CNT + 64 * CNT_P1S; E.misc = MISC; E.done = done;
          pg8::gemm_phase<EpiP1T<true>, SchedP1>(lds, 2048, 2048, S, E); }
        if (G == 256) {
            const int c = blockIdx.x;
            deferred_prep(P, lds, G, wave, lane);
            pool_unit<false>(P, lds, c >> 6, (c >> 4) & 3, c & 15);
            rglru_unit<false>(P, lds, c >> 6, (c >> 3) & 7, c & 7);
            wait_done(done);
            attn_unit(P, lds, c >> 6, (c >> 4) & 3, c & 15);
            {
              const int s0 = c < 80 ? c : (c < 160 ? 80 + 3 * (c - 80) : 320 + 2 * (c - 160)), ns = c < 80 ? 1 : (c < 160 ? 3 : 2);
              for (int k = 0; k < ns; ++k) sattn_unit(P, lds, (s0 + k) >> 2, (s0 + k) & 3); }
            if (c >= 224) rglru_unit<true>(P, lds, 0, (c - 224) >> 2, (c - 224) & 3);
            else if (c >= 192) pool_unit<true>(P, lds, 0, (c - 192) >> 3, (c - 192) & 7);
        } else {
        deferred_prep(P, lds, G, wave, lane);
        wait_done(done);
        for (int u = blockIdx.x; u < NU; u += G) {
            int r = u;
            if (r < U_RGP) { rglru_unit<false>(P, lds, r >> 6, (r >> 3) & 7, r & 7); continue; } r -= U_RGP;
            if (r < U_RGS) { rglru_unit<true>(P, lds, 0, r >> 2, r & 3); continue; } r -= U_RGS;
            if (r < U_ATT) { attn_unit(P, lds, r >> 6, (r >> 4) & 3, r & 15); continue; } r -= U_ATT;
            if (r < U_PP) { pool_unit<false>(P, lds, r >> 6, (r >> 4) & 3, r & 15); continue; } r -= U_PP;
            if (r < U_PS) { pool_unit<true>(P, lds, 0, r >> 3, r & 7); continue; } r -= U_PS;
            sattn_unit(P, lds, r >> 2, r & 3);
        }
        }
        __syncthreads();
        if (BOTH(2)) GSYNC(9);
    }
    if (IN(3)) {
        SchedP3 S; S.G = G; S.c = blockIdx.x; S.to.init(32, 8); S.OALL = (const char*)(P.ws + WS_OALL); S.WbT = (const char*)(P.ws + WS_WBT);
        EpiP3 E; E.Z = (const bf16_t*)(P.ws + WS_Z); E.PART = (bf16_t*)(P.ws + WS_PART); E.MERGED = (bf16_t*)(P.ws + WS_MERGED); E.slabs = (float*)(P.ws + WS_U); E.cnt = (unsigned*)(P.ws + WS_CTL) + CW_CNT + 64 * CNT_P3S; E.misc = MISC; E.done3 = (unsigned*)(P.ws + WS_CTL) + CW_DONE + 128;
        pg8::gemm_phase<EpiP3, SchedP3>(lds, DMIX, DMIX, S, E);
        if (BOTH(3) && !IN(4)) GSYNC(9);
    }
    if (IN(4)) {
        SchedP4 S; S.G = G; S.c = blockIdx.x; S.to.init(32, 8); S.MERGED = (const char*)(P.ws + WS_MERGED); S.WoT = (const char*)(P.ws + WS_WOT); S.done3 = (unsigned*)(P.ws + WS_CTL) + CW_DONE + 128;
        { pg8::Unit u0; if (S.next(0, u0)) { if (tid == 0) poll_count(S.done3 + 64 * u0.pm, u0.kind == 0 ? 8u : 96u); } __syncthreads(); }
        EpiP4 E; E.OUTF = (bf16_t*)(P.ws + WS_OUTB); E.slabs = (float*)(P.ws + WS_U + 24 * MiB); E.cnt = (unsigned*)(P.ws + WS_CTL) + CW_CNT + 64 * CNT_P4S; E.misc = MISC; E.done4 = (unsigned*)(P.ws + WS_CTL) + CW_DONE4;
        pg8::gemm_phase<EpiP4, SchedP4>(lds, DM, DM, S, E);
        if (BOTH(4) && G != 256) GSYNC(9);
    }
    if (IN(5)) {
        if (G == 256 && IN(4)) {
            unsigned* done4 = (unsigned*)(P.ws + WS_CTL) + CW_DONE4;
            pg8::TileOrder to; to.init(32, 8); int pm, pn; to.map(blockIdx.x, pm, pn);
            if (tid == 0) poll_count(done4 + 64 * pm, 8u);
            __syncthreads();
            p5_rows(P, pm * 256 + pn * 32 + wave, 8, pm * 256 + pn * 32 + 32, lane);
            if (pm >= 16 && pm < 18) {
                const int sr = ((pm - 16) * 8 + pn) * 8;
                if (tid == 0) poll_count(done4 + 64 * 32, 32u);
                __syncthreads();
                p5_rows(P, MP + sr + wave, 8, MP + sr + 8, lane);
            }
        } else p5_rows(P, blockIdx.x * 8 + wave, G * 8, MTOT, lane);
    }
#undef IN
#undef BOTH
}

extern "C" void kernel_launch(void* const* d_in, const int* in_sizes, int n_in, void* d_out, int out_size, void* d_ws, size_t ws_size, hipStream_t stream) {
    static int grid = 0;
    if (grid == 0) {
        if (n_in != 24 || (size_t)out_size != OUT_TOTAL || ws_size < WS_END) { fprintf(stderr, "kernel_launch: unexpected problem (n_in %d, out %d, ws %zu); nothing launched\n", n_in, out_size, ws_size); grid = -1; return; }
        int dev = 0, cus = 0, per_cu = 0;
        if (hipGetDevice(&dev) != hipSuccess || hipDeviceGetAttribute(&cus, hipDeviceAttributeMultiprocessorCount, dev) != hipSuccess) { grid = -1; return; }
        if (hipFuncSetAttribute((const void*)fwd_kernel, hipFuncAttributeMaxDynamicSharedMemorySize, LDS_BYTES) != hipSuccess) { fprintf(stderr, "kernel_launch: hipFuncSetAttribute failed\n"); grid = -1; return; }
        if (hipOccupancyMaxActiveBlocksPerMultiprocessor(&per_cu, (const void*)fwd_kernel, 512, LDS_BYTES) != hipSuccess || per_cu < 1) { fprintf(stderr, "kernel_launch: occupancy query failed (%d)\n", per_cu); (void)hipGetLastError(); grid = -1; return; }
        grid = cus * per_cu;
    }
    if (grid < 0) return;
    Params p{};
    p.x_prompt = (const float*)d_in[0]; p.x_sample = (const float*)d_in[1]; p.mem = (const float*)d_in[2]; p.st_h = (const float*)d_in[3]; p.st_conv = (const float*)d_in[4]; p.st_pool = (const float*)d_in[5];
    p.cache_k = (const float*)d_in[6]; p.cache_v = (const float*)d_in[7]; p.g_pre = (const float*)d_in[8]; p.w_in = (const float*)d_in[9]; p.conv_w = (const float*)d_in[10]; p.conv_b = (const float*)d_in[11];
    p.w_rg_a = (const float*)d_in[12]; p.b_rg_a = (const float*)d_in[13]; p.w_rg_x = (const float*)d_in[14]; p.b_rg_x = (const float*)d_in[15]; p.lam = (const float*)d_in[16]; p.w_pool = (const float*)d_in[17];
    p.pool_scale = (const float*)d_in[18]; p.g_mem = (const float*)d_in[19]; p.w_kv = (const float*)d_in[20]; p.w_branch = (const float*)d_in[21]; p.w_out = (const float*)d_in[22]; p.g_post = (const float*)d_in[23];
    p.out = (float*)d_out; p.ws = (unsigned char*)d_ws;
    if (hipMemsetAsync((char*)d_ws + WS_CTL, 0, CTL_ZERO_BYTES, stream) != hipSuccess) { fprintf(stderr, "kernel_launch: memset failed\n"); return; }
#if MK_N_LAUNCHES == 1
    p.ph_lo = 0; p.ph_hi = 6;
    void* args[] = {&p};
    hipError_t e = hipLaunchCooperativeKernel((const void*)fwd_kernel, dim3(grid), dim3(512), args, LDS_BYTES, stream);
    if (e != hipSuccess) fprintf(stderr, "kernel_launch: cooperative launch failed: %s (grid %d)\n", hipGetErrorString(e), grid);
#else
    for (int ph = 0; ph < 6; ++ph) { p.ph_lo = ph; p.ph_hi = ph + 1; hipLaunchKernelGGL(fwd_kernel, dim3(grid), dim3(512), LDS_BYTES, stream, p); }
#endif
}
```

Measured before the change: 717.2 us.

## Pre-tile weights and merged activations into LDS-image layout for contiguous GEMM staging

Weight transposes for w_in, w_kv, w_branch and w_out now write directly into a pre-swizzled tile image that matches the LDS staging layout. The GEMM phases get ld=0 to select contiguous block loads instead of strided row loads. The P3 epilogue writes MERGED in the same image format so P4 can stream both operands contiguously. The P1 epilogue also gets new fragment layouts for the gate and Q outputs, and attention reads Q through the new layout. This aims to cut strided global-to-LDS traffic and improve coalescing, but adds more complex indexing with a risk of layout mismatches.

After: 706.8 us (median of 2 runs). Within noise of the previous version (-1.5%).

```diff
diff --git a/kernel.hip b/kernel.hip
--- a/kernel.hip
+++ b/kernel.hip
@@ -139,6 +139,7 @@
 constexpr int BM = 256, BK = 64, HALF = 128, HTB = HALF * BK * 2, STAGE_BYTES = 8 * HTB, NXCD = 8, WGM = 4;
 __device__ __forceinline__ int lds_byte(int r, int c) { const int st = (r >> 4) * 2 + (c >> 5), rr = r & 15, cc = c & 31, ob = rr * 64 + cc * 2; return st * 1024 + (ob ^ (((ob >> 9) & 1) << 5)); }
 __device__ __forceinline__ void stage_rc(int b, int& R, int& C) { const int st = b / 1024, sb = b % 1024, swz = sb ^ (((sb >> 9) & 1) << 5); R = (st >> 1) * 16 + swz / 64; C = (st & 1) * 32 + (swz % 64) / 2; }
+__device__ __forceinline__ int perm32_inv(int y) { return 16 * ((y >> 2) & 1) + 4 * (y >> 3) + (y & 3); }
 __device__ __forceinline__ int perm32(int rho) { const int n = rho >> 4, i = rho & 15; return 8 * (i >> 2) + 4 * n + (i & 3); }
 
 struct Unit { const char* A; const char* B; int pm, pn, kind, aux, nt, half, ks, grp; };
@@ -158,9 +159,9 @@
     unsigned voffA[2], voffB[2];
 #pragma unroll
     for (int i = 0; i < 2; ++i) { int R, C; stage_rc(tid * 16 + i * 8192, R, C); const int Rb = (R & ~31) + perm32(R & 31);
-        voffA[i] = (unsigned)(R * lda + C) * 2u; voffB[i] = (unsigned)(Rb * ldb + C) * 2u; }
-    const size_t kstep = (size_t)(BK * 2);
-    const size_t hstepA = (size_t)HALF * lda * 2, hstepB = (size_t)HALF * ldb * 2;
+        voffA[i] = lda ? (unsigned)(R * lda + C) * 2u : (unsigned)(tid * 16 + i * 8192); voffB[i] = ldb ? (unsigned)(Rb * ldb + C) * 2u : (unsigned)(tid * 16 + i * 8192); }
+    const size_t kstepA = lda ? (size_t)(BK * 2) : (size_t)(2 * HTB), kstepB = ldb ? (size_t)(BK * 2) : (size_t)(2 * HTB);
+    const size_t hstepA = lda ? (size_t)HALF * lda * 2 : (size_t)HTB, hstepB = ldb ? (size_t)HALF * ldb * 2 : (size_t)HTB;
     const unsigned ldsw = (unsigned)wid * 1024u;
     const int aoff = lds_byte(wr * 64 + fr, fq * 8), boff = lds_byte(wc * 32 + fr, fq * 8);
 #define PG8_SA(b, h) (((b) * 2 + (h)) * HTB)
@@ -191,7 +192,7 @@
     PG8_STAGE(PG8_SB(0, 0), cB, voffB); PG8_STAGE(PG8_SB(0, 1), cB + hstepB, voffB); PG8_STAGE(PG8_SA(0, 0), cA, voffA); PG8_STAGE(PG8_SA(0, 1), cA + hstepA, voffA);
     if (wr == 1) PG8_BAR;
     PG8_WAIT_V(2); PG8_BAR;
-    PG8_STAGE(PG8_SB(1, 0), cB + kstep, voffB); PG8_STAGE(PG8_SA(1, 0), cA + kstep, voffA); PG8_STAGE(PG8_SB(1, 1), cB + hstepB + kstep, voffB);
+    PG8_STAGE(PG8_SB(1, 0), cB + kstepB, voffB); PG8_STAGE(PG8_SA(1, 0), cA + kstepA, voffA); PG8_STAGE(PG8_SB(1, 1), cB + hstepB + kstepB, voffB);
     PG8_WAIT_V(6); PG8_BAR;
     for (;;) {
         const bool has_next = S.next(ui + 1, nxt);
@@ -200,9 +201,9 @@
         for (int t = 0; t < nt; t += 2) {
             const bool last = (t == nt - 2);
             if (last && has_next) S.a_ready(nxt);
-            const char* a1 = cA + (size_t)(t + 1) * kstep;
-            const char* a2 = last ? nA : cA + (size_t)(t + 2) * kstep; const char* b2 = last ? nB : cB + (size_t)(t + 2) * kstep;
-            const char* a3 = a2 + kstep; const char* b3 = b2 + kstep;
+            const char* a1 = cA + (size_t)(t + 1) * kstepA;
+            const char* a2 = last ? nA : cA + (size_t)(t + 2) * kstepA; const char* b2 = last ? nB : cB + (size_t)(t + 2) * kstepB;
+            const char* a3 = a2 + kstepA; const char* b3 = b2 + kstepB;
             PG8_LDB(B0, 0, 0); PG8_LDB(B1, 0, 1); PG8_SCHED; PG8_LDA(At, 0, 0); PG8_STAGE(PG8_SA(1, 1), a1 + hstepA, voffA);
             PG8_WAIT_V(8); PG8_WAIT_L(0); PG8_BAR; PG8_MMA(0, 0, At, B0); PG8_MMA(0, 1, At, B1); PG8_BAR; PG8_SCHED;
             PG8_LDA(At, 0, 1); PG8_STAGE(PG8_SB(0, 0), b2, voffB); PG8_STAGE(PG8_SB(0, 1), b2 + hstepB, voffB); PG8_STAGE(PG8_SA(0, 0), a2, voffA);
@@ -314,6 +315,11 @@
 __device__ __forceinline__ bf16_t* gate_frag_ptr(bf16_t* Z, int pm, int colbase, int f) {
     const int tid = threadIdx.x;
     return Z + (size_t)(pm * 256 + 16 * f + (tid >> 5)) * DIN + colbase + (tid & 31) * 8;
+}
+__device__ __forceinline__ bf16_t* q_frag_ptr(bf16_t* Z, int rg, int colbase, int ks) {
+    const int lane = threadIdx.x & 63;
+    const int o = (((rg & 15) * 8 + ks) * 64 + lane);
+    return Z + (size_t)((rg >> 4) * 256 + (o >> 5)) * DIN + colbase + (o & 31) * 8;
 }
 struct SchedP1 {
     int mode; int G, c; pg8::TileOrder to; const char* U; const char* WinT; const char* MEMN; const char* WkvT;
@@ -348,10 +354,14 @@
         if (!EXTRA || u.kind != 2) {
             const int seg = u.pn >> 2;
             const int act = (seg >= 6) ? 2 : ((seg & 1) ? 1 : 0);
+            const int lay = EXTRA ? 0 : (act == 2 ? 1 : (seg == 4 ? 2 : 0));
+            const int tidv = threadIdx.x;
+            const int lanebase = lay == 1 ? (tidv >> 5) * DIN + (tidv & 31) * 8 : (lay == 2 ? ((tidv >> 5) & 1) * DIN + (tidv & 31) * 8 : (wr * 64 + fr) * DIN + wc * 32 + 8 * fq);
+            bf16_t* tb = Z + (size_t)u.pm * 256 * DIN + u.pn * 256 + lanebase;
 #pragma unroll
             for (int ai = 0; ai < 2; ++ai) { if (ai == 1 && u.half) break;
 #pragma unroll
-                for (int m = 0; m < 4; ++m) { bf16_t* rowp = Z + (size_t)(row0 + ai * 128 + m * 16) * DIN + col0;
+                for (int m = 0; m < 4; ++m) {
 #pragma unroll
                     for (int bj = 0; bj < 2; ++bj) { if (EXTRA && !((cm >> ((ai * 2 + bj) * 4 + m)) & 1u)) continue;
                         f32x4 v0 = acc[ai][bj][m][0], v1 = acc[ai][bj][m][1];
@@ -362,9 +372,8 @@
 #pragma unroll
                             for (int j = 0; j < 4; ++j) { v0[j] = sigmoid_f(v0[j]); v1[j] = sigmoid_f(v1[j]); } }
                         u32x4 w; w.x = cvt_pk_bf16(v0[0], v0[1]); w.y = cvt_pk_bf16(v0[2], v0[3]); w.z = cvt_pk_bf16(v1[0], v1[1]); w.w = cvt_pk_bf16(v1[2], v1[3]);
-                        bf16_t* dst = rowp + bj * 128;
-                        if (!EXTRA && act == 2) dst = gate_frag_ptr(Z, u.pm, u.pn * 256, (ai * 4 + m) * 2 + bj);
-                        __builtin_nontemporal_store(w, (u32x4*)dst); } } }
+                        const int co = lay == 1 ? 16 * ((ai * 4 + m) * 2 + bj) * DIN : (lay == 2 ? ((((ai * 8 + wr * 4 + m) & 15) * 8 + bj * 4 + wc) * 2) * DIN : (ai * 128 + m * 16) * DIN + bj * 128);
+                        __builtin_nontemporal_store(w, (u32x4*)(tb + co)); } } }
             if (EXTRA) publish(1);
         } else {
             const bool isV = u.pn >= 4;
@@ -405,14 +414,18 @@
         }
         if (e >= 96 && i < 3 * nmine) { const int ti = i / 3, j = i - 3 * ti; const int L = ti * G + c;
             int pm, pn; to.map(L, pm, pn);
-            u.A = OALL + ((size_t)pm * 256 * DMIX + (size_t)j * 1024) * 2; u.B = WbT + ((size_t)pn * 256 * DMIX + (size_t)j * 1024) * 2; u.pm = pm; u.pn = pn; u.kind = 0; u.aux = j; u.nt = 16; u.half = 0; u.ks = 0; u.grp = 0; return true; }
+            u.A = OALL + ((size_t)pm * 256 * DMIX + (size_t)j * 1024) * 2; u.B = WbT + (size_t)pn * 256 * DMIX * 2 + (size_t)j * 1024 * 512; u.pm = pm; u.pn = pn; u.kind = 0; u.aux = j; u.nt = 16; u.half = 0; u.ks = 0; u.grp = 0; return true; }
         if (G != 256) e = (i - 3 * nmine) * G + c;
         if (e >= 96) return false;
         const int pn = e / 12, r = e - 12 * pn, j = r >> 2, k4 = r & 3;
-        u.A = OALL + ((size_t)32 * 256 * DMIX + (size_t)j * 1024 + (size_t)k4 * 256) * 2; u.B = WbT + ((size_t)pn * 256 * DMIX + (size_t)j * 1024 + (size_t)k4 * 256) * 2;
+        u.A = OALL + ((size_t)32 * 256 * DMIX + (size_t)j * 1024 + (size_t)k4 * 256) * 2; u.B = WbT + (size_t)pn * 256 * DMIX * 2 + ((size_t)j * 1024 + (size_t)k4 * 256) * 512;
         u.pm = 32; u.pn = pn; u.kind = 1; u.aux = j; u.nt = 4; u.half = 1; u.ks = r; u.grp = pn; return true;
     }
 };
+__device__ __forceinline__ unsigned merged_img_off(int pm, int pn, int ai, int m, int bj, int wr, int wc, int fr, int fq) {
+    const unsigned blk = (unsigned)pm * (32u * 2u * pg8::HTB) + (unsigned)(pn * 4 + 2 * bj + (wc >> 1)) * (2u * pg8::HTB) + (unsigned)ai * pg8::HTB + (unsigned)((4 * wr + m) * 2 + (wc & 1)) * 1024u;
+    return blk + (unsigned)((fr * 64 + fq * 16) ^ ((fr >> 3) << 5));
+}
 struct EpiP3 {
     const bf16_t* Z; bf16_t* PART; bf16_t* MERGED; float* slabs; unsigned* cnt; volatile LAS unsigned* misc; unsigned* done3;
     __device__ __forceinline__ void operator()(f32x4 (&acc)[2][2][4][2], const pg8::Unit& u, int wr, int wc, int fr, int fq) const {
@@ -441,7 +454,7 @@
                         p1[0] += bf_lo(gg.z) * a1[0]; p1[1] += bf_hi(gg.z) * a1[1]; p1[2] += bf_lo(gg.w) * a1[2]; p1[3] += bf_hi(gg.w) * a1[3];
                         u32x4 w; w.x = cvt_pk_bf16(p0[0], p0[1]); w.y = cvt_pk_bf16(p0[2], p0[3]); w.z = cvt_pk_bf16(p1[0], p1[1]); w.w = cvt_pk_bf16(p1[2], p1[3]);
                         if (j < 2) *(u32x4*)(PART + ((size_t)((u.pm * 8 + u.pn) * 16 + (ai * 4 + m) * 2 + bj) * 512 + threadIdx.x) * 8) = w;
-                        else __builtin_amdgcn_raw_buffer_store_b128(w, mrs, (unsigned)(row * DM + col) * 2u, 0, 16); } }
+                        else __builtin_amdgcn_raw_buffer_store_b128(w, mrs, merged_img_off(u.pm, u.pn, ai, m, bj, wr, wc, fr, fq), 0, 16); } }
             }
             if (j == 2) publish_count_wt(done3 + 64 * u.pm);
         } else {
@@ -461,7 +474,7 @@
                 for (int bj = 0; bj < 2; ++bj) { if (!((cm >> (bj * 4 + m)) & 1u)) continue;
                     const int col = col0 + bj * 128; const f32x4 p0 = acc[0][bj][m][0], p1 = acc[0][bj][m][1];
                     u32x4 w; w.x = cvt_pk_bf16(p0[0], p0[1]); w.y = cvt_pk_bf16(p0[2], p0[3]); w.z = cvt_pk_bf16(p1[0], p1[1]); w.w = cvt_pk_bf16(p1[2], p1[3]);
-                    __builtin_amdgcn_raw_buffer_store_b128(w, mrs2, (unsigned)(row * DM + col) * 2u, 0, 16); } }
+                    __builtin_amdgcn_raw_buffer_store_b128(w, mrs2, merged_img_off(32, u.pn, 0, m, bj, wr, wc, fr, fq), 0, 16); } }
             publish_count_wt(done3 + 64 * 32);
         }
     }
@@ -480,7 +493,7 @@
         if (G != 256) e = L - 32 * 8 - 48;
         if (e < 0 || e >= 32) return false;
         const int pn = e >> 2, ks = e & 3;
-        u.A = MERGED + ((size_t)32 * 256 * DM + (size_t)ks * 512) * 2; u.B = WoT + ((size_t)pn * 256 * DM + (size_t)ks * 512) * 2; u.pm = 32; u.pn = pn; u.kind = 1; u.aux = 0; u.nt = 8; u.half = 1; u.ks = ks; u.grp = pn; return true;
+        u.A = MERGED + (size_t)32 * 256 * DM * 2 + (size_t)ks * 512 * 512; u.B = WoT + (size_t)pn * 256 * DM * 2 + (size_t)ks * 512 * 512; u.pm = 32; u.pn = pn; u.kind = 1; u.aux = 0; u.nt = 8; u.half = 1; u.ks = ks; u.grp = pn; return true;
     }
     __device__ __forceinline__ void a_ready(const pg8::Unit& n) const {
         if (threadIdx.x == 0) poll_count(done3 + 64 * n.pm, n.kind == 0 ? 8u : 96u);
@@ -507,6 +520,7 @@
     }
 };
 
+template <bool IMG>
 __device__ __forceinline__ void p0_transpose_item(const float* W, int N, bf16_t* WT, int ldt, LAS float* scr, int kb, int nb, int lane) {
     const int k0 = 64 * kb, n0 = 64 * nb;
     f32x4 v[16];
@@ -519,7 +533,9 @@
 #pragma unroll
     for (int j = 0; j < 8; ++j) { const int n = (lane >> 3) + 8 * j; const LAS float* s = scr + (8 * c) * 68 + (n ^ ((c & 3) << 3));
         u32x4 o; o.x = pk2(s[0 * 68], s[1 * 68]); o.y = pk2(s[2 * 68], s[3 * 68]); o.z = pk2(s[4 * 68], s[5 * 68]); o.w = pk2(s[6 * 68], s[7 * 68]);
-        *(u32x4*)(WT + (size_t)(n0 + n) * ldt + k0 + 8 * c) = o; }
+        if (IMG) { const int ng = n0 + n, r = ng & 255, nh = r & 127, R = (nh & ~31) + pg8::perm32_inv(nh & 31);
+            *(u32x4*)((char*)WT + ((size_t)(ng >> 8) * (ldt >> 6) + kb) * (2 * pg8::HTB) + (r >> 7) * pg8::HTB + pg8::lds_byte(R, 8 * c)) = o; }
+        else *(u32x4*)(WT + (size_t)(n0 + n) * ldt + k0 + 8 * c) = o; }
     asm volatile("s_waitcnt lgkmcnt(0)" ::: "memory");
 }
 __device__ __forceinline__ void rms_row_to_bf16(const float* xrow, const float* g, bf16_t* orow, int lane) {
@@ -541,12 +557,12 @@
     constexpr int NITEMS = I_WIN + I_WKV + I_RG + I_WP;
     for (int it = gw; it < NITEMS; it += NGW) {
         int r = it;
-        if (r < I_WIN) { p0_transpose_item(P.w_in, DIN, WinT, 2048, scr, r / 192, r % 192, lane); continue; } r -= I_WIN;
-        if (r < I_WKV) { p0_transpose_item(P.w_kv, 2048, WkvT, 2048, scr, r / 32, r % 32, lane); continue; } r -= I_WKV;
+        if (r < I_WIN) { p0_transpose_item<true>(P.w_in, DIN, WinT, 2048, scr, r / 192, r % 192, lane); continue; } r -= I_WIN;
+        if (r < I_WKV) { p0_transpose_item<true>(P.w_kv, 2048, WkvT, 2048, scr, r / 32, r % 32, lane); continue; } r -= I_WKV;
         if (r < I_RG) { const int gate = r >> 5, blk = (r >> 2) & 7, sub = r & 3;
-            p0_transpose_item((gate ? P.w_rg_x : P.w_rg_a) + blk * 16384, 128, WrgT + (size_t)(gate * 8 + blk) * 16384, 128, scr, sub >> 1, sub & 1, lane); continue; } r -= I_RG;
+            p0_transpose_item<false>((gate ? P.w_rg_x : P.w_rg_a) + blk * 16384, 128, WrgT + (size_t)(gate * 8 + blk) * 16384, 128, scr, sub >> 1, sub & 1, lane); continue; } r -= I_RG;
         { const int grp = r >> 4, sub = r & 15;
-            p0_transpose_item(P.w_pool + grp * 65536, 256, WpT + (size_t)grp * 65536, 256, scr, sub >> 2, sub & 3, lane); }
+            p0_transpose_item<false>(P.w_pool + grp * 65536, 256, WpT + (size_t)grp * 65536, 256, scr, sub >> 2, sub & 3, lane); }
     }
     { unsigned long long* GR = (unsigned long long*)(P.ws + WS_GR); for (int i = blockIdx.x * 512 + threadIdx.x; i < 4 * 8 * 16 * 128; i += G * 512) GR[i] = ~0ull; }
     bf16_t* U = (bf16_t*)(P.ws + WS_U); bf16_t* MEMN = (bf16_t*)(P.ws + WS_MEMN);
@@ -568,8 +584,8 @@
     bf16_t* WbT = (bf16_t*)(P.ws + WS_WBT); bf16_t* WoT = (bf16_t*)(P.ws + WS_WOT);
     constexpr int I_WB = 48 * 32, I_WO = 32 * 32;
     for (int it = gw; it < I_WB + I_WO; it += NGW) {
-        if (it < I_WB) p0_transpose_item(P.w_branch, 2048, WbT, 3072, scr, it / 32, it % 32, lane);
-        else { const int r = it - I_WB; p0_transpose_item(P.w_out, 2048, WoT, 2048, scr, r / 32, r % 32, lane); }
+        if (it < I_WB) p0_transpose_item<true>(P.w_branch, 2048, WbT, 3072, scr, it / 32, it % 32, lane);
+        else { const int r = it - I_WB; p0_transpose_item<true>(P.w_out, 2048, WoT, 2048, scr, r / 32, r % 32, lane); }
     }
     for (int r = gw; r < NS * 14 + NS * 2; r += NGW) {
         const float* src; float* dst;
@@ -809,9 +825,9 @@
     __syncthreads();
     attn_stage(lds, KB + (size_t)(b * 256) * 1024 + h * 256, wid, lane);
     bf16x8 qf[8];
-    { const bf16_t* qp = Z + (size_t)(m0 + fr) * DIN + ZC_Q + h * 256 + 8 * fq;
-#pragma unroll
-      for (int ks = 0; ks < 8; ++ks) qf[ks] = *(const bf16x8*)(qp + 32 * ks); }
+    {
+#pragma unroll
+      for (int ks = 0; ks < 8; ++ks) qf[ks] = *(const bf16x8*)q_frag_ptr((bf16_t*)Z, m0 >> 4, ZC_Q + h * 256, ks); }
     asm volatile("s_waitcnt vmcnt(0)" ::: "memory");
     __syncthreads();
     f32x4 st[16];
@@ -963,8 +979,8 @@
     if (IN(1)) {
         SchedP1 S; S.mode = 0; S.G = G; S.c = blockIdx.x; S.to.init(32, 48); S.U = (const char*)(P.ws + WS_U); S.WinT = (const char*)(P.ws + WS_WINT); S.MEMN = (const char*)(P.ws + WS_MEMN); S.WkvT = (const char*)(P.ws + WS_WKVT);
         EpiP1T<false> E; E.Z = (bf16_t*)(P.ws + WS_Z); E.out = P.out; E.KB = (bf16_t*)(P.ws + WS_KB); E.VT = (bf16_t*)(P.ws + WS_VT); E.slabs = (float*)(P.ws + WS_OALL); E.cnt = (unsigned*)(P.ws + WS_CTL) + CW_CNT + 64 * CNT_P1S; E.misc = MISC; E.done = (unsigned*)(P.ws + WS_CTL) + CW_DONE;
-        if (PROBE_REPEAT == 1) { pg8::gemm_phase<EpiP1T<false>, SchedP1>(lds, 2048, 2048, S, E); GSYNC(9); }
-        pg8::gemm_phase<EpiP1T<false>, SchedP1>(lds, 2048, 2048, S, E);
+        if (PROBE_REPEAT == 1) { pg8::gemm_phase<EpiP1T<false>, SchedP1>(lds, 2048, 0, S, E); GSYNC(9); }
+        pg8::gemm_phase<EpiP1T<false>, SchedP1>(lds, 2048, 0, S, E);
         if (BOTH(1)) GSYNC(9);
     }
     if (IN(2)) {
@@ -973,7 +989,7 @@
         unsigned* done = (unsigned*)(P.ws + WS_CTL) + CW_DONE;
         { SchedP1 S; S.mode = 1; S.G = G; S.c = blockIdx.x; S.to.init(32, 48); S.U = (const char*)(P.ws + WS_U); S.WinT = (const char*)(P.ws + WS_WINT); S.MEMN = (const char*)(P.ws + WS_MEMN); S.WkvT = (const char*)(P.ws + WS_WKVT);
           EpiP1T<true> E; E.Z = (bf16_t*)(P.ws + WS_Z); E.out = P.out; E.KB = (bf16_t*)(P.ws + WS_KB); E.VT = (bf16_t*)(P.ws + WS_VT); E.slabs = (float*)(P.ws + WS_PART); E.cnt = (unsigned*)(P.ws + WS_CTL) + CW_CNT + 64 * CNT_P1S; E.misc = MISC; E.done = done;
-          pg8::gemm_phase<EpiP1T<true>, SchedP1>(lds, 2048, 2048, S, E); }
+          pg8::gemm_phase<EpiP1T<true>, SchedP1>(lds, 2048, 0, S, E); }
         if (G == 256) {
             const int c = blockIdx.x;
             deferred_prep(P, lds, G, wave, lane);
@@ -1005,14 +1021,14 @@
     if (IN(3)) {
         SchedP3 S; S.G = G; S.c = blockIdx.x; S.to.init(32, 8); S.OALL = (const char*)(P.ws + WS_OALL); S.WbT = (const char*)(P.ws + WS_WBT);
         EpiP3 E; E.Z = (const bf16_t*)(P.ws + WS_Z); E.PART = (bf16_t*)(P.ws + WS_PART); E.MERGED = (bf16_t*)(P.ws + WS_MERGED); E.slabs = (float*)(P.ws + WS_U); E.cnt = (unsigned*)(P.ws + WS_CTL) + CW_CNT + 64 * CNT_P3S; E.misc = MISC; E.done3 = (unsigned*)(P.ws + WS_CTL) + CW_DONE + 128;
-        pg8::gemm_phase<EpiP3, SchedP3>(lds, DMIX, DMIX, S, E);
+        pg8::gemm_phase<EpiP3, SchedP3>(lds, DMIX, 0, S, E);
         if (BOTH(3) && !IN(4)) GSYNC(9);
     }
     if (IN(4)) {
         SchedP4 S; S.G = G; S.c = blockIdx.x; S.to.init(32, 8); S.MERGED = (const char*)(P.ws + WS_MERGED); S.WoT = (const char*)(P.ws + WS_WOT); S.done3 = (unsigned*)(P.ws + WS_CTL) + CW_DONE + 128;
         { pg8::Unit u0; if (S.next(0, u0)) { if (tid == 0) poll_count(S.done3 + 64 * u0.pm, u0.kind == 0 ? 8u : 96u); } __syncthreads(); }
         EpiP4 E; E.OUTF = (bf16_t*)(P.ws + WS_OUTB); E.slabs = (float*)(P.ws + WS_U + 24 * MiB); E.cnt = (unsigned*)(P.ws + WS_CTL) + CW_CNT + 64 * CNT_P4S; E.misc = MISC; E.done4 = (unsigned*)(P.ws + WS_CTL) + CW_DONE4;
-        pg8::gemm_phase<EpiP4, SchedP4>(lds, DM, DM, S, E);
+        pg8::gemm_phase<EpiP4, SchedP4>(lds, 0, 0, S, E);
         if (BOTH(4) && G != 256) GSYNC(9);
     }
     if (IN(5)) {
```
